# Performance work log

Hardware: AMD Instinct MI355X
Metric: run time of the kernel (lower is better)

## Reference

```python
"""One layer of a hybrid diffusion / flow-matching backbone over latent tokens with a context prefix.

Inputs:
  x     (BATCH, SEQ, D_MODEL)      noisy latent tokens (raster-flattened grid, row = t // GRID_W, col = t % GRID_W)
  c     (BATCH, D_MODEL)           per-sample conditioning vector (timestep + pooled condition)
  ctx   (BATCH, CTX_LEN, D_MODEL)  context token sequence (un-noised prefix, no grid)
  c_ctx (D_MODEL,)                 learned constant conditioning vector for context tokens
  + per-layer weights (stacked along a leading DEPTH axis)
Output:
  (BATCH, SEQ, D_MODEL) latent stream after DEPTH layers and a final RMSNorm.

Layer = [adaLN-modulated RMSNorm -> parallel token mixers (bidirectional S5 diagonal SSM + GLU,
short gated convolution) merged by per-channel sigmoid gates -> output projection -> gated residual]
then [adaLN-modulated RMSNorm -> gated MLP with 3x3 depthwise grid convolution -> gated residual].
"""
import math
import jax, jax.numpy as jnp
from jax import lax

D_MODEL = 1024
BATCH = 32
SEQ = 2048
DEPTH = 1

CTX_LEN = 256
GRID_W = 64
SSM_WIDTH = 512
SSM_GROUP = 16
SSM_GROUPS = SSM_WIDTH // SSM_GROUP
SSM_STATE = 64
DT_MIN = 1e-3
DT_MAX = 1e-1
SSM_C_STD = 0.5
SCONV_WIDTH = 512
SCONV_K = 3
FFN_HIDDEN = 2816
FFN_K = 3
N_BRANCH = 2
PROJ_COLS = SSM_WIDTH + 3 * SCONV_WIDTH + N_BRANCH * D_MODEL
N_MOD = 6
EPS = 1e-6


def rmsnorm(x, g):
    xf = x.astype(jnp.float32)
    r = lax.rsqrt(jnp.mean(xf * xf, axis=-1, keepdims=True) + EPS)
    return (xf * r).astype(x.dtype) * g


def modulate(h, shift, scale):
    return h * (1 + scale) + shift


def adaln(cond, w, b):
    m = jax.nn.silu(cond) @ w + b
    return jnp.split(m, N_MOD, axis=-1)


def s5_discretise(lam_re, lam_im, log_dt, b_re, b_im):
    lam = lax.complex(lam_re.astype(jnp.float32), lam_im.astype(jnp.float32))
    dt = jnp.exp(log_dt.astype(jnp.float32))[:, None]
    a_bar = jnp.exp(lam * dt)
    b = lax.complex(b_re.astype(jnp.float32), b_im.astype(jnp.float32))
    b_bar = ((a_bar - 1) / lam)[..., None] * b
    return a_bar, b_bar


def _lin_rec_combine(e1, e2):
    a1, b1 = e1
    a2, b2 = e2
    return a1 * a2, a2 * b1 + b2


def s5_states(u, a_bar, b_bar, init, reverse):
    uf = u.astype(jnp.float32)
    if reverse:
        uf = uf[:, ::-1]
    bu = jnp.einsum('blgh,gph->lbgp', uf.astype(jnp.complex64), b_bar)
    if init is not None:
        bu = bu.at[0].add(a_bar * init)
    a = jnp.broadcast_to(a_bar, (bu.shape[0], 1) + a_bar.shape)
    _, states = lax.associative_scan(_lin_rec_combine, (a, bu), axis=0)
    return states


def s5_readout(states, c_re, c_im, reverse):
    c = lax.complex(c_re.astype(jnp.float32), c_im.astype(jnp.float32))
    y = jnp.real(jnp.einsum('lbgp,ghp->blgh', states, c))
    return y[:, ::-1] if reverse else y


def s5_glu(y, w, b):
    z = jax.nn.gelu(y)
    return z * jax.nn.sigmoid(z @ w + b)


def s5_branch(u_lat, u_ctx, lam_re, lam_im, log_dt, b_re, b_im, c_re, c_im, d_skip, glu_w, glu_b, ctx_out):
    bsz, seq, _ = u_lat.shape
    ctx_len = u_ctx.shape[1]
    ul = u_lat.reshape(bsz, seq, SSM_GROUPS, SSM_GROUP)
    uc = u_ctx.reshape(bsz, ctx_len, SSM_GROUPS, SSM_GROUP)
    y_lat = d_skip * u_lat.astype(jnp.float32)
    y_ctx = d_skip * u_ctx.astype(jnp.float32) if ctx_out else None
    for direction in range(2):
        rev = direction == 1
        a_bar, b_bar = s5_discretise(lam_re[direction], lam_im[direction], log_dt[direction],
                                     b_re[direction], b_im[direction])
        s_ctx = s5_states(uc, a_bar, b_bar, None, rev)
        s_lat = s5_states(ul, a_bar, b_bar, s_ctx[-1], rev)
        y_lat = y_lat + s5_readout(s_lat, c_re[direction], c_im[direction], rev).reshape(bsz, seq, SSM_WIDTH)
        if ctx_out:
            y_ctx = y_ctx + s5_readout(s_ctx, c_re[direction], c_im[direction], rev).reshape(bsz, ctx_len, SSM_WIDTH)
    y_lat = s5_glu(y_lat, glu_w, glu_b).astype(u_lat.dtype)
    if ctx_out:
        y_ctx = s5_glu(y_ctx, glu_w, glu_b).astype(u_ctx.dtype)
    return y_lat, y_ctx


def depthwise_conv1d(x, w):
    return lax.conv_general_dilated(x, w[:, None, :], window_strides=(1,), padding='SAME',
                                    dimension_numbers=('NWC', 'WIO', 'NWC'),
                                    feature_group_count=x.shape[-1])


def depthwise_conv2d(x, w, rows, cols):
    bsz, seq, ch = x.shape
    y = lax.conv_general_dilated(x.reshape(bsz, rows, cols, ch), w[:, :, None, :],
                                 window_strides=(1, 1), padding='SAME',
                                 dimension_numbers=('NHWC', 'HWIO', 'NHWC'),
                                 feature_group_count=ch)
    return y.reshape(bsz, seq, ch)


def mixer_merge(p, y_a, sconv_w, proj_a, proj_b, w_out):
    o = SSM_WIDTH
    w = SCONV_WIDTH
    b_gate = p[..., o:o + w]
    c_gate = p[..., o + w:o + 2 * w]
    x_val = p[..., o + 2 * w:o + 3 * w]
    o2 = o + 3 * w
    gate_a = jax.nn.sigmoid(p[..., o2:o2 + D_MODEL])
    gate_b = jax.nn.sigmoid(p[..., o2 + D_MODEL:o2 + 2 * D_MODEL])
    y_b = b_gate * depthwise_conv1d(c_gate * x_val, sconv_w)
    merged = gate_a * (y_a @ proj_a) + gate_b * (y_b @ proj_b)
    return merged @ w_out


def conv_ffn(h, rows, cols, w_up, conv_w, w_down):
    u = depthwise_conv2d(h @ w_up, conv_w, rows, cols)
    a, v = jnp.split(u, 2, axis=-1)
    return (jax.nn.silu(a) * v) @ w_down


def setup_inputs(seed: int = 0) -> dict:
    key = jax.random.key(seed)
    ks = jax.random.split(key, 32)
    f32 = jnp.float32
    G, P, H = SSM_GROUPS, SSM_STATE, SSM_GROUP
    n_idx = jnp.arange(P, dtype=f32)
    lam_re = -0.5 + 0.01 * jax.random.normal(ks[8], (DEPTH, 2, G, P), f32)
    lam_im = math.pi * n_idx + 0.01 * jax.random.normal(ks[9], (DEPTH, 2, G, P), f32)
    log_dt = jax.random.uniform(ks[10], (DEPTH, 2, G), f32, math.log(DT_MIN), math.log(DT_MAX))
    return {
        'x': jax.random.normal(ks[0], (BATCH, SEQ, D_MODEL), f32),
        'c': jax.random.normal(ks[1], (BATCH, D_MODEL), f32),
        'ctx': jax.random.normal(ks[2], (BATCH, CTX_LEN, D_MODEL), f32),
        'c_ctx': jax.random.normal(ks[3], (D_MODEL,), f32),
        'mod_w': jax.random.normal(ks[4], (DEPTH, D_MODEL, N_MOD * D_MODEL), f32) * 0.5 * D_MODEL ** -0.5,
        'mod_b': 0.01 * jax.random.normal(ks[5], (DEPTH, N_MOD * D_MODEL), f32),
        'norm1_g': 1.0 + 0.02 * jax.random.normal(ks[6], (DEPTH, D_MODEL), f32),
        'norm2_g': 1.0 + 0.02 * jax.random.normal(ks[7], (DEPTH, D_MODEL), f32),
        'w_in': jax.random.normal(ks[11], (DEPTH, D_MODEL, PROJ_COLS), f32) * D_MODEL ** -0.5,
        'ssm_lambda_re': lam_re,
        'ssm_lambda_im': lam_im,
        'ssm_log_dt': log_dt,
        'ssm_b_re': jax.random.normal(ks[12], (DEPTH, 2, G, P, H), f32) * (2 * H) ** -0.5,
        'ssm_b_im': jax.random.normal(ks[13], (DEPTH, 2, G, P, H), f32) * (2 * H) ** -0.5,
        'ssm_c_re': jax.random.normal(ks[14], (DEPTH, 2, G, H, P), f32) * SSM_C_STD,
        'ssm_c_im': jax.random.normal(ks[15], (DEPTH, 2, G, H, P), f32) * SSM_C_STD,
        'ssm_d': jax.random.normal(ks[16], (DEPTH, SSM_WIDTH), f32),
        'ssm_glu_w': jax.random.normal(ks[17], (DEPTH, SSM_WIDTH, SSM_WIDTH), f32) * SSM_WIDTH ** -0.5,
        'ssm_glu_b': 0.01 * jax.random.normal(ks[18], (DEPTH, SSM_WIDTH), f32),
        'sconv_w': jax.random.normal(ks[19], (DEPTH, SCONV_K, SCONV_WIDTH), f32) * SCONV_K ** -0.5,
        'proj_a': jax.random.normal(ks[20], (DEPTH, SSM_WIDTH, D_MODEL), f32) * SSM_WIDTH ** -0.5,
        'proj_b': jax.random.normal(ks[21], (DEPTH, SCONV_WIDTH, D_MODEL), f32) * SCONV_WIDTH ** -0.5,
        'w_out': jax.random.normal(ks[22], (DEPTH, D_MODEL, D_MODEL), f32) * D_MODEL ** -0.5,
        'ffn_w_up': jax.random.normal(ks[23], (DEPTH, D_MODEL, 2 * FFN_HIDDEN), f32) * D_MODEL ** -0.5,
        'ffn_conv_w': jax.random.normal(ks[24], (DEPTH, FFN_K, FFN_K, 2 * FFN_HIDDEN), f32) / FFN_K,
        'ffn_w_down': jax.random.normal(ks[25], (DEPTH, FFN_HIDDEN, D_MODEL), f32) * FFN_HIDDEN ** -0.5,
        'final_g': 1.0 + 0.02 * jax.random.normal(ks[26], (D_MODEL,), f32),
    }


def reference(x, c, ctx, c_ctx, mod_w, mod_b, norm1_g, norm2_g, w_in, ssm_lambda_re, ssm_lambda_im,
              ssm_log_dt, ssm_b_re, ssm_b_im, ssm_c_re, ssm_c_im, ssm_d, ssm_glu_w, ssm_glu_b,
              sconv_w, proj_a, proj_b, w_out, ffn_w_up, ffn_conv_w, ffn_w_down, final_g):
    rows = x.shape[1] // GRID_W
    ctx_len = ctx.shape[1]
    for i in range(DEPTH):
        last = i == DEPTH - 1
        sh1, sc1, g1, sh2, sc2, g2 = adaln(c[:, None, :], mod_w[i], mod_b[i])
        csh1, csc1, cg1, csh2, csc2, cg2 = adaln(c_ctx[None, None, :], mod_w[i], mod_b[i])

        h = modulate(rmsnorm(x, norm1_g[i]), sh1, sc1)
        hc = modulate(rmsnorm(ctx, norm1_g[i]), csh1, csc1)
        p = h @ w_in[i]
        pc = hc @ (w_in[i][:, :SSM_WIDTH] if last else w_in[i])
        y_a, y_a_ctx = s5_branch(p[..., :SSM_WIDTH], pc[..., :SSM_WIDTH],
                                 ssm_lambda_re[i], ssm_lambda_im[i], ssm_log_dt[i],
                                 ssm_b_re[i], ssm_b_im[i], ssm_c_re[i], ssm_c_im[i],
                                 ssm_d[i], ssm_glu_w[i], ssm_glu_b[i], not last)
        x = x + g1 * mixer_merge(p, y_a, sconv_w[i], proj_a[i], proj_b[i], w_out[i])
        if not last:
            ctx = ctx + cg1 * mixer_merge(pc, y_a_ctx, sconv_w[i], proj_a[i], proj_b[i], w_out[i])

        h2 = modulate(rmsnorm(x, norm2_g[i]), sh2, sc2)
        x = x + g2 * conv_ffn(h2, rows, GRID_W, ffn_w_up[i], ffn_conv_w[i], ffn_w_down[i])
        if not last:
            hc2 = modulate(rmsnorm(ctx, norm2_g[i]), csh2, csc2)
            ctx = ctx + cg2 * conv_ffn(hc2, 1, ctx_len, ffn_w_up[i], ffn_conv_w[i], ffn_w_down[i])
    return rmsnorm(x, final_g)
```

## Files before the change

### kernel.hip

```cpp
#include <hip/hip_runtime.h>
#include <hip/hip_cooperative_groups.h>
#include <stdint.h>
#include <cstdio>
namespace cg = cooperative_groups;

#ifndef MK_ONE_LAUNCH
#define MK_ONE_LAUNCH 1
#endif
#ifndef OPT_MASK
#define OPT_MASK 0xFF
#endif

typedef unsigned short bf16_t;
typedef float f32x4 __attribute__((ext_vector_type(4)));
typedef float f32x2 __attribute__((ext_vector_type(2)));
typedef unsigned u32x4 __attribute__((ext_vector_type(4)));
typedef unsigned u32x2 __attribute__((ext_vector_type(2)));
typedef short bf16x8 __attribute__((ext_vector_type(8)));
#define LAS __attribute__((address_space(3)))

constexpr int D = 1024, NB = 32, SEQ = 2048, CTXL = 256;
constexpr int M = NB * SEQ;
constexpr int MC = NB * CTXL;
constexpr int PCOLS = 4096, SW = 512, NG = 32, GH = 16, PS = 64;
constexpr int FH = 2816, F2 = 5632;
constexpr int TCH = 64;
constexpr int NCL = SEQ / TCH;
constexpr int NCC = CTXL / TCH;
constexpr int AGK = TCH * GH + 4 * PS;
constexpr int AGR = NB * NCL + NB * NCC;
constexpr int PW = PCOLS - SW;
constexpr int HALF_ROWS = M / 2;
constexpr float EPS = 1e-6f;

constexpr size_t MiB = 1ull << 20;
constexpr size_t WS_CTL = 0;
constexpr size_t WS_MOD = 64 * 1024;
constexpr size_t WS_BIASUP = 1 * MiB;
constexpr size_t WS_SS1 = 2 * MiB;
constexpr size_t WS_SS2 = 2 * MiB + 256 * 1024;
constexpr size_t CTL_ZERO_BYTES = 3 * MiB;
constexpr size_t WS_WIN = 4 * MiB;
constexpr size_t WS_WGLU = 12 * MiB;
constexpr size_t WS_WPA = 13 * MiB;
constexpr size_t WS_WPB = 14 * MiB;
constexpr size_t WS_WOUT = 15 * MiB;
constexpr size_t WS_WUP = 17 * MiB;
constexpr size_t WS_WDOWN = 28 * MiB;
constexpr size_t WS_OP = 34 * MiB;
constexpr size_t WS_WE = 114 * MiB;
constexpr size_t WS_P = 130 * MiB;
constexpr size_t WS_H = 578 * MiB;
constexpr size_t WS_AG = 722 * MiB;
constexpr size_t WS_E = 812 * MiB;
constexpr size_t WS_YBR = 850 * MiB;
constexpr size_t WS_Z = 914 * MiB;
constexpr size_t WS_YA = 578 * MiB;
constexpr size_t WS_MERGED = 722 * MiB;
constexpr size_t WS_X1S = 130 * MiB;
constexpr size_t WS_UP = 258 * MiB;
constexpr size_t WS_ACT = 610 * MiB;
constexpr size_t WS_KT = 1016 * MiB;
constexpr size_t WS_APW = 1020 * MiB;
constexpr size_t WS_NEED = 1024 * MiB;

__device__ __forceinline__ float bf2f(bf16_t v) { return __uint_as_float(((unsigned)v) << 16); }
__device__ __forceinline__ bf16_t f2bf(float f) { unsigned u = __float_as_uint(f); return (bf16_t)((u + 0x7fffu + ((u >> 16) & 1u)) >> 16); }
__device__ __forceinline__ float sigmoidf_(float x) { return 1.f / (1.f + __expf(-x)); }
__device__ __forceinline__ float siluf_(float x) { return x * sigmoidf_(x); }
__device__ __forceinline__ float gelu_tanh(float x) { const float k = 0.7978845608028654f; return 0.5f * x * (1.f + tanhf(k * (x + 0.044715f * x * x * x))); }
__device__ __forceinline__ float wave_sum(float v) {
#pragma unroll
    for (int o = 1; o < 64; o <<= 1) v += __shfl_xor(v, o);
    return v;
}
__device__ __forceinline__ float fsig(float x) { return __builtin_amdgcn_rcpf(1.f + __builtin_amdgcn_exp2f(-1.4426950408889634f * x)); }
__device__ __forceinline__ float fgelu(float x) { const float y = 1.5957691216057308f * (x + 0.044715f * x * x * x); return x * fsig(y); }
__device__ __forceinline__ unsigned cvt_pk_bf16(float lo, float hi) { unsigned r; asm volatile("v_cvt_pk_bf16_f32 %0, %1, %2" : "=v"(r) : "v"(lo), "v"(hi)); return r; }
__device__ __forceinline__ u32x4 pack8(const f32x4 a, const f32x4 b) { u32x4 w; w.x = cvt_pk_bf16(a[0], a[1]); w.y = cvt_pk_bf16(a[2], a[3]); w.z = cvt_pk_bf16(b[0], b[1]); w.w = cvt_pk_bf16(b[2], b[3]); return w; }
__device__ __forceinline__ void unpack8(const u32x4 w, f32x4& a, f32x4& b) {
    a[0] = __uint_as_float(w.x << 16); a[1] = __uint_as_float(w.x & 0xffff0000u); a[2] = __uint_as_float(w.y << 16); a[3] = __uint_as_float(w.y & 0xffff0000u);
    b[0] = __uint_as_float(w.z << 16); b[1] = __uint_as_float(w.z & 0xffff0000u); b[2] = __uint_as_float(w.w << 16); b[3] = __uint_as_float(w.w & 0xffff0000u); }

__device__ __forceinline__ void ssm_disc(float lr, float li, float dt, float& ar, float& ai, float& qr, float& qi) {
    const float ex = expf(lr * dt); float sn, cs; sincosf(li * dt, &sn, &cs);
    ar = ex * cs; ai = ex * sn;
    float sh, chh; sincosf(0.5f * li * dt, &sh, &chh);
    const float xr = expm1f(lr * dt) * cs - 2.f * sh * sh, xi = ex * sn;
    const float den = lr * lr + li * li;
    qr = (xr * lr + xi * li) / den; qi = (xi * lr - xr * li) / den;
}
__device__ __forceinline__ void ssm_apow(float lr, float li, float dt, float k, float& pr, float& pi) {
    const float ex = expf(lr * dt * k); float sn, cs; sincosf(li * dt * k, &sn, &cs); pr = ex * cs; pi = ex * sn;
}

__global__ void k_mod(const float* c, const float* c_ctx, const float* mod_w, const float* mod_b, float* MOD) {
    int n = blockIdx.x * blockDim.x + threadIdx.x; int r = blockIdx.y;
    if (n >= 6 * D) return;
    const float* cond = r < NB ? c + (size_t)r * D : c_ctx;
    float acc = 0.f;
    for (int k = 0; k < D; ++k) acc += siluf_(cond[k]) * mod_w[(size_t)k * 6 * D + n];
    MOD[(size_t)r * 6 * D + n] = acc + mod_b[n];
}
__global__ void k_norm1(const float* x, const float* ctx, const float* g, const float* MOD, bf16_t* H) {
    int row = blockIdx.x * (blockDim.x / 64) + (threadIdx.x >> 6); int lane = threadIdx.x & 63;
    if (row >= M + MC) return;
    const float* xr; int mr;
    if (row < M) { xr = x + (size_t)row * D; mr = row / SEQ; } else { xr = ctx + (size_t)(row - M) * D; mr = NB; }
    const float* sh = MOD + (size_t)mr * 6 * D; const float* sc = sh + D;
    float ss = 0.f;
    for (int k = lane; k < D; k += 64) { float v = xr[k]; ss += v * v; }
    ss = wave_sum(ss);
    float r = rsqrtf(ss / D + EPS);
    for (int k = lane; k < D; k += 64) H[(size_t)row * D + k] = f2bf(xr[k] * r * g[k] * (1.f + sc[k]) + sh[k]);
}
template <class Epi>
__global__ void __launch_bounds__(256) k_gemm(const bf16_t* A, int lda, const float* W, int ldw, int K, Epi epi) {
    __shared__ float As[16][65];
    __shared__ float Ws[16][64];
    const int tx = threadIdx.x & 15, ty = threadIdx.x >> 4;
    const int m0 = blockIdx.y * 64, n0 = blockIdx.x * 64;
    float acc[4][4];
#pragma unroll
    for (int i = 0; i < 4; ++i)
#pragma unroll
        for (int j = 0; j < 4; ++j) acc[i][j] = 0.f;
    for (int k0 = 0; k0 < K; k0 += 16) {
#pragma unroll
        for (int i = 0; i < 4; ++i) { int idx = threadIdx.x + i * 256; int r = idx >> 4, kk = idx & 15; As[kk][r] = bf2f(A[(size_t)(m0 + r) * lda + k0 + kk]); }
#pragma unroll
        for (int i = 0; i < 4; ++i) { int idx = threadIdx.x + i * 256; int kk = idx >> 6, cc = idx & 63; Ws[kk][cc] = W[(size_t)(k0 + kk) * ldw + n0 + cc]; }
        __syncthreads();
#pragma unroll
        for (int kk = 0; kk < 16; ++kk) {
            float a[4], b[4];
#pragma unroll
            for (int i = 0; i < 4; ++i) a[i] = As[kk][ty * 4 + i];
#pragma unroll
            for (int j = 0; j < 4; ++j) b[j] = Ws[kk][tx * 4 + j];
#pragma unroll
            for (int i = 0; i < 4; ++i)
#pragma unroll
                for (int j = 0; j < 4; ++j) acc[i][j] += a[i] * b[j];
        }
        __syncthreads();
    }
#pragma unroll
    for (int i = 0; i < 4; ++i)
#pragma unroll
        for (int j = 0; j < 4; ++j) epi(m0 + ty * 4 + i, n0 + tx * 4 + j, acc[i][j]);
}
struct EpiIn {
    bf16_t* AG; bf16_t* P;
    __device__ void operator()(int m, int n, float v) const {
        if (n < SW) { int b = m / SEQ, t = m % SEQ, g = n / GH, h = n % GH;
            AG[((size_t)g * AGR + b * NCL + t / TCH) * AGK + (t % TCH) * GH + h] = f2bf(v); }
        else P[(size_t)m * PW + (n - SW)] = f2bf(n >= 2048 ? sigmoidf_(v) : v);
    }
};
struct EpiInCtx {
    bf16_t* AG;
    __device__ void operator()(int m, int n, float v) const {
        int b = m / CTXL, t = m % CTXL, g = n / GH, h = n % GH;
        AG[((size_t)g * AGR + NB * NCL + b * NCC + t / TCH) * AGK + (t % TCH) * GH + h] = f2bf(v);
    }
};
struct EpiGluN { const bf16_t* Z; const float* bias; bf16_t* YA;
    __device__ void operator()(int m, int n, float v) const { float z = bf2f(Z[(size_t)m * SW + n]); YA[(size_t)m * SW + n] = f2bf(z * sigmoidf_(v + bias[n])); } };
struct EpiProjAN { const bf16_t* P; bf16_t* MG;
    __device__ void operator()(int m, int n, float v) const { float ga = bf2f(P[(size_t)m * PW + 1536 + n]); MG[(size_t)m * D + n] = f2bf(ga * v); } };
struct EpiProjBN { const bf16_t* P; bf16_t* MG;
    __device__ void operator()(int m, int n, float v) const { float gb = bf2f(P[(size_t)m * PW + 2560 + n]); MG[(size_t)m * D + n] = f2bf(bf2f(MG[(size_t)m * D + n]) + gb * v); } };
struct EpiOutN { const float* x; const float* MOD; const float* n2g; float* X1; bf16_t* X1S;
    __device__ void operator()(int m, int n, float v) const { int b = m / SEQ; const float* md = MOD + (size_t)b * 6 * D;
        float x1 = x[(size_t)m * D + n] + md[2 * D + n] * v; X1[(size_t)m * D + n] = x1;
        X1S[(size_t)m * D + n] = f2bf(x1 * n2g[n] * (1.f + md[4 * D + n])); } };
struct EpiUpN { const float* SS1; const float* BIASUP; bf16_t* UP; int row0; int pad;
    __device__ void operator()(int m, int n, float v) const { int mg = row0 + m; int b = mg / SEQ;
        float r = rsqrtf(SS1[mg] / D + EPS); UP[(size_t)m * F2 + n] = f2bf(v * r + BIASUP[(size_t)b * F2 + n]); } };
struct EpiDownN { const float* MOD; float* X; int row0; int pad;
    __device__ void operator()(int m, int n, float v) const { int mg = row0 + m; int b = mg / SEQ;
        X[(size_t)mg * D + n] += MOD[(size_t)b * 6 * D + 5 * D + n] * v; } };

__global__ void __launch_bounds__(64) k_ssm(const bf16_t* AG, const float* lam_re, const float* lam_im, const float* log_dt,
                                           const float* b_re, const float* b_im, const float* c_re, const float* c_im, const float* dsk,
                                           float* YF, bf16_t* Z) {
    const int b = blockIdx.x, g = blockIdx.y, p = threadIdx.x;
    float* yf = YF + ((size_t)(b * NG + g) * SEQ) * GH;
    for (int dir = 0; dir < 2; ++dir) {
        const float lr = lam_re[(dir * NG + g) * PS + p], li = lam_im[(dir * NG + g) * PS + p];
        const float dt = expf(log_dt[dir * NG + g]);
        float ar, ai, qr, qi; ssm_disc(lr, li, dt, ar, ai, qr, qi);
        float br[GH], bi[GH], cr[GH], ci[GH];
#pragma unroll
        for (int h = 0; h < GH; ++h) {
            const float tr = b_re[(((size_t)dir * NG + g) * PS + p) * GH + h], ti = b_im[(((size_t)dir * NG + g) * PS + p) * GH + h];
            br[h] = qr * tr - qi * ti; bi[h] = qr * ti + qi * tr;
            cr[h] = c_re[(((size_t)dir * NG + g) * GH + h) * PS + p]; ci[h] = c_im[(((size_t)dir * NG + g) * GH + h) * PS + p];
        }
        float sr = 0.f, si = 0.f;
        for (int n = 0; n < CTXL + SEQ; ++n) {
            const bf16_t* up; int t = 0; bool lat;
            if (n < CTXL) { int j = dir == 0 ? n : CTXL - 1 - n; lat = false;
                up = AG + ((size_t)g * AGR + NB * NCL + b * NCC + j / TCH) * AGK + (j % TCH) * GH; }
            else { t = dir == 0 ? n - CTXL : SEQ - 1 - (n - CTXL); lat = true;
                up = AG + ((size_t)g * AGR + b * NCL + t / TCH) * AGK + (t % TCH) * GH; }
            float u[GH];
#pragma unroll
            for (int h = 0; h < GH; ++h) u[h] = bf2f(up[h]);
            float bur = 0.f, bui = 0.f;
#pragma unroll
            for (int h = 0; h < GH; ++h) { bur += br[h] * u[h]; bui += bi[h] * u[h]; }
            const float nr = ar * sr - ai * si + bur, ni = ar * si + ai * sr + bui; sr = nr; si = ni;
            if (lat) {
                float mine = 0.f;
#pragma unroll
                for (int h = 0; h < GH; ++h) { float v = wave_sum(cr[h] * sr - ci[h] * si); if (p == h) mine = v; }
                if (p < GH) {
                    if (dir == 0) yf[(size_t)t * GH + p] = mine;
                    else { float uu = 0.f;
#pragma unroll
                        for (int h = 0; h < GH; ++h) if (p == h) uu = u[h];
                        float y = dsk[g * GH + p] * uu + yf[(size_t)t * GH + p] + mine;
                        Z[((size_t)b * SEQ + t) * SW + g * GH + p] = f2bf(gelu_tanh(y)); }
                }
            }
        }
    }
}
__global__ void k_ybr(const bf16_t* P, const float* sw, bf16_t* YBR) {
    size_t idx = (size_t)blockIdx.x * blockDim.x + threadIdx.x; if (idx >= (size_t)M * SW) return;
    int m = (int)(idx / SW), ch = (int)(idx % SW); int t = m % SEQ;
    float acc = 0.f;
#pragma unroll
    for (int k = 0; k < 3; ++k) { int tt = t + k - 1; if (tt < 0 || tt >= SEQ) continue; size_t mm = (size_t)(m + k - 1);
        acc += sw[k * SW + ch] * bf2f(P[mm * PW + 512 + ch]) * bf2f(P[mm * PW + 1024 + ch]); }
    YBR[idx] = f2bf(bf2f(P[(size_t)m * PW + ch]) * acc);
}
__global__ void k_rowss(const float* X, float* SS) {
    int row = blockIdx.x * (blockDim.x / 64) + (threadIdx.x >> 6); int lane = threadIdx.x & 63; if (row >= M) return;
    float ss = 0.f; for (int k = lane; k < D; k += 64) { float v = X[(size_t)row * D + k]; ss += v * v; }
    ss = wave_sum(ss); if (lane == 0) SS[row] = ss;
}
__global__ void k_biasup(const float* MOD, const float* wup, float* BIASUP) {
    int n = blockIdx.x * blockDim.x + threadIdx.x; int b = blockIdx.y; if (n >= F2) return;
    const float* sh2 = MOD + (size_t)b * 6 * D + 3 * D; float acc = 0.f;
    for (int k = 0; k < D; ++k) acc += sh2[k] * wup[(size_t)k * F2 + n];
    BIASUP[(size_t)b * F2 + n] = acc;
}
__global__ void k_conv(const bf16_t* UP, const float* cw, bf16_t* ACT) {
    size_t idx = (size_t)blockIdx.x * blockDim.x + threadIdx.x; if (idx >= (size_t)HALF_ROWS * FH) return;
    int m = (int)(idx / FH), j = (int)(idx % FH); int t = m % SEQ; int r = t / 64, c = t % 64;
    float a = 0.f, v = 0.f;
#pragma unroll
    for (int ky = 0; ky < 3; ++ky)
#pragma unroll
        for (int kx = 0; kx < 3; ++kx) { int rr = r + ky - 1, cc = c + kx - 1; if (rr < 0 || rr >= 32 || cc < 0 || cc >= 64) continue;
            size_t mm = (size_t)(m + (ky - 1) * 64 + (kx - 1));
            a += cw[(ky * 3 + kx) * F2 + j] * bf2f(UP[mm * F2 + j]); v += cw[(ky * 3 + kx) * F2 + FH + j] * bf2f(UP[mm * F2 + FH + j]); }
    ACT[idx] = f2bf(siluf_(a) * v);
}
__global__ void k_final(float* X, const float* fg) {
    int row = blockIdx.x * (blockDim.x / 64) + (threadIdx.x >> 6); int lane = threadIdx.x & 63; if (row >= M) return;
    float* xr = X + (size_t)row * D; float ss = 0.f;
    for (int k = lane; k < D; k += 64) { float v = xr[k]; ss += v * v; }
    ss = wave_sum(ss); float r = rsqrtf(ss / D + EPS);
    for (int k = lane; k < D; k += 64) xr[k] = xr[k] * r * fg[k];
}

namespace pg8 {
constexpr int BM = 256, BK = 64, HALF = 128, HTB = HALF * BK * 2, STAGE_BYTES = 8 * HTB, NXCD = 8, WGM = 8;
__host__ __device__ __forceinline__ int lds_byte(int r, int c) { const int st = (r >> 4) * 2 + (c >> 5), rr = r & 15, cc = c & 31, ob = rr * 64 + cc * 2; return st * 1024 + (ob ^ (((ob >> 9) & 1) << 5)); }
__host__ __device__ __forceinline__ void stage_rc(int b, int& R, int& C) { const int st = b / 1024, sb = b % 1024, swz = sb ^ (((sb >> 9) & 1) << 5); R = (st >> 1) * 16 + swz / 64; C = (st & 1) * 32 + (swz % 64) / 2; }
__host__ __device__ __forceinline__ int perm32(int rho) { const int n = rho >> 4, i = rho & 15; return 8 * (i >> 2) + 4 * n + (i & 3); }

struct Unit { const char* A; const char* B; int pm, pn, z; };

struct PlainSched {
    const char* A; const char* B; size_t a_tile, b_tile; int nM, nN, nwg, G, c, z;
    __device__ void init(const void* A_, int lda, const void* B_, int ldb, int Mr, int N, int G_, int c_, int z_) {
        A = (const char*)A_; B = (const char*)B_; a_tile = (size_t)BM * lda * 2; b_tile = (size_t)BM * ldb * 2; nM = Mr / BM; nN = N / BM; nwg = nM * nN; G = G_; c = c_; z = z_; }
    __device__ bool next(int i, Unit& u) const {
        const long L = (long)i * G + c; if (L >= nwg) return false;
        int wgid = (int)L; { const int q = nwg / NXCD, r = nwg % NXCD, xcd = wgid % NXCD, off = wgid / NXCD; wgid = (xcd < r ? xcd * (q + 1) : r * (q + 1) + (xcd - r) * q) + off; }
        const int nig = WGM * nN, gid = wgid / nig, fm = gid * WGM, gsz = (nM - fm) < WGM ? (nM - fm) : WGM;
        u.pm = fm + ((wgid % nig) % gsz); u.pn = (wgid % nig) / gsz; u.z = z;
        u.A = A + (size_t)u.pm * a_tile; u.B = B + (size_t)u.pn * b_tile; return true;
    }
};
struct BatchSched {
    const char* A; const char* B; size_t a_tile, b_tile, a_z, b_z; int nM, nN, per_z, zpx, gpx, x, j;
    __device__ void init(const void* A_, int lda, size_t a_z_, const void* B_, int ldb, size_t b_z_, int nM_, int nN_, int nZ, int G, int c) {
        A = (const char*)A_; B = (const char*)B_; a_tile = (size_t)BM * lda * 2; b_tile = (size_t)BM * ldb * 2; a_z = a_z_; b_z = b_z_;
        nM = nM_; nN = nN_; per_z = nM_ * nN_; zpx = nZ / NXCD; gpx = G / NXCD; x = c % NXCD; j = c / NXCD; }
    __device__ bool next(int i, Unit& u) const {
        const int q = i * gpx + j; if (j >= gpx || q >= zpx * per_z) return false;
        const int z = x * zpx + q / per_z, r = q % per_z; u.pm = r % nM; u.pn = r / nM; u.z = z;
        u.A = A + (size_t)z * a_z + (size_t)u.pm * a_tile; u.B = B + (size_t)z * b_z + (size_t)u.pn * b_tile; return true;
    }
};

template <class Epi, class Sched>
__device__ __forceinline__ void gemm_phase(LAS unsigned char* lds, const int K, const int lda, const int ldb, const Sched& S, const Epi& E) {
    const int tid = threadIdx.x, wid = __builtin_amdgcn_readfirstlane(tid >> 6), lane = tid & 63, wr = wid >> 2, wc = wid & 3, fr = lane & 15, fq = lane >> 4;
    const int nt = K / BK;
    unsigned voffA[2], voffB[2];
#pragma unroll
    for (int i = 0; i < 2; ++i) { int R, C; stage_rc(tid * 16 + i * 8192, R, C); const int Rb = Epi::PERM ? ((R & ~31) + perm32(R & 31)) : R;
        voffA[i] = (unsigned)(R * lda + C) * 2u; voffB[i] = (unsigned)(Rb * ldb + C) * 2u; }
    const size_t kstep = (size_t)(BK * 2);
    const size_t hstepA = (size_t)HALF * lda * 2, hstepB = (size_t)HALF * ldb * 2;
    const unsigned ldsw = (unsigned)wid * 1024u;
    const int aoff = lds_byte(wr * 64 + fr, fq * 8), boff = lds_byte(wc * 32 + fr, fq * 8);
#define PG8_SA(b, h) (((b) * 2 + (h)) * HTB)
#define PG8_SB(b, h) ((4 + (b) * 2 + (h)) * HTB)
#define PG8_STAGE(bufoff, gbase, voff) do { _Pragma("unroll") for (int _i = 0; _i < 2; ++_i) \
        __builtin_amdgcn_global_load_lds((const unsigned*)((const char*)(gbase) + (voff)[_i]), (LAS unsigned*)(lds + (bufoff) + ldsw + _i * 8192), 16, 0, 0); } while (0)
#define PG8_LDA(dst, b, h) do { _Pragma("unroll") for (int m = 0; m < 4; ++m) _Pragma("unroll") for (int k = 0; k < 2; ++k) dst[m][k] = *(const LAS bf16x8*)(lds + PG8_SA(b, h) + aoff + m * 2048 + k * 1024); } while (0)
#define PG8_LDB(dst, b, h) do { _Pragma("unroll") for (int n = 0; n < 2; ++n) _Pragma("unroll") for (int k = 0; k < 2; ++k) dst[n][k] = *(const LAS bf16x8*)(lds + PG8_SB(b, h) + boff + n * 2048 + k * 1024); } while (0)
#define PG8_MMA(ai, bj, At, Bt) do { __builtin_amdgcn_s_setprio(1); _Pragma("unroll") for (int m = 0; m < 4; ++m) _Pragma("unroll") for (int n = 0; n < 2; ++n) _Pragma("unroll") for (int k = 0; k < 2; ++k) \
        acc[ai][bj][m][n] = __builtin_amdgcn_mfma_f32_16x16x32_bf16(Bt[n][k], At[m][k], acc[ai][bj][m][n], 0, 0, 0); __builtin_amdgcn_s_setprio(0); } while (0)
#define PG8_WAIT_V(n) asm volatile("s_waitcnt vmcnt(" #n ")" ::: "memory")
#define PG8_WAIT_L(n) asm volatile("s_waitcnt lgkmcnt(" #n ")" ::: "memory")
#define PG8_BAR __builtin_amdgcn_s_barrier()
#define PG8_SCHED __builtin_amdgcn_sched_barrier(0)
    Unit cur, nxt; int ui = 0;
    if (!S.next(0, cur)) return;
    f32x4 acc[2][2][4][2];
#pragma unroll
    for (int a = 0; a < 2; ++a)
#pragma unroll
        for (int b = 0; b < 2; ++b)
#pragma unroll
            for (int m = 0; m < 4; ++m)
#pragma unroll
                for (int n = 0; n < 2; ++n) acc[a][b][m][n] = (f32x4){0.f, 0.f, 0.f, 0.f};
    bf16x8 At[4][2], B0[2][2], B1[2][2];
    const char* cA = cur.A; const char* cB = cur.B;
    PG8_STAGE(PG8_SB(0, 0), cB, voffB); PG8_STAGE(PG8_SB(0, 1), cB + hstepB, voffB); PG8_STAGE(PG8_SA(0, 0), cA, voffA); PG8_STAGE(PG8_SA(0, 1), cA + hstepA, voffA);
    if (wr == 1) PG8_BAR;
    PG8_WAIT_V(2); PG8_BAR;
    PG8_STAGE(PG8_SB(1, 0), cB + kstep, voffB); PG8_STAGE(PG8_SA(1, 0), cA + kstep, voffA); PG8_STAGE(PG8_SB(1, 1), cB + hstepB + kstep, voffB);
    PG8_WAIT_V(6); PG8_BAR;
    for (;;) {
        const bool has_next = S.next(ui + 1, nxt);
        const char* nA = has_next ? nxt.A : cA; const char* nB = has_next ? nxt.B : cB;
        for (int t = 0; t < nt; t += 2) {
            const bool last = (t == nt - 2);
            const char* a1 = cA + (size_t)(t + 1) * kstep;
            const char* a2 = last ? nA : cA + (size_t)(t + 2) * kstep; const char* b2 = last ? nB : cB + (size_t)(t + 2) * kstep;
            const char* a3 = a2 + kstep; const char* b3 = b2 + kstep;
            PG8_LDB(B0, 0, 0); PG8_LDB(B1, 0, 1); PG8_SCHED; PG8_LDA(At, 0, 0); PG8_STAGE(PG8_SA(1, 1), a1 + hstepA, voffA);
            PG8_WAIT_V(8); PG8_WAIT_L(0); PG8_BAR; PG8_MMA(0, 0, At, B0); PG8_MMA(0, 1, At, B1); PG8_BAR; PG8_SCHED;
            PG8_LDA(At, 0, 1); PG8_STAGE(PG8_SB(0, 0), b2, voffB); PG8_STAGE(PG8_SB(0, 1), b2 + hstepB, voffB); PG8_STAGE(PG8_SA(0, 0), a2, voffA);
            PG8_WAIT_V(8); PG8_WAIT_L(0); PG8_BAR; PG8_MMA(1, 0, At, B0); PG8_MMA(1, 1, At, B1); PG8_BAR; PG8_SCHED;
            PG8_LDB(B0, 1, 0); PG8_LDB(B1, 1, 1); PG8_SCHED; PG8_LDA(At, 1, 0); PG8_STAGE(PG8_SA(0, 1), a2 + hstepA, voffA);
            PG8_WAIT_V(8); PG8_WAIT_L(0); PG8_BAR; PG8_MMA(0, 0, At, B0); PG8_MMA(0, 1, At, B1); PG8_BAR; PG8_SCHED;
            PG8_LDA(At, 1, 1); PG8_STAGE(PG8_SB(1, 0), b3, voffB); PG8_STAGE(PG8_SB(1, 1), b3 + hstepB, voffB); PG8_STAGE(PG8_SA(1, 0), a3, voffA);
            PG8_WAIT_V(8); PG8_WAIT_L(0); PG8_BAR; PG8_MMA(1, 0, At, B0); PG8_MMA(1, 1, At, B1); PG8_BAR; PG8_SCHED;
        }
        if (wr == 0) PG8_BAR;
        E(acc, cur, wr, wc, fr, fq);
        if (!has_next) break;
#pragma unroll
        for (int a = 0; a < 2; ++a)
#pragma unroll
            for (int b = 0; b < 2; ++b)
#pragma unroll
                for (int m = 0; m < 4; ++m)
#pragma unroll
                    for (int n = 0; n < 2; ++n) acc[a][b][m][n] = (f32x4){0.f, 0.f, 0.f, 0.f};
        cur = nxt; cA = nA; cB = nB; ++ui;
        if (wr == 1) PG8_BAR;
    }
    PG8_WAIT_V(0);
    PG8_BAR;
#undef PG8_SA
#undef PG8_SB
#undef PG8_STAGE
#undef PG8_LDA
#undef PG8_LDB
#undef PG8_MMA
#undef PG8_WAIT_V
#undef PG8_WAIT_L
#undef PG8_BAR
#undef PG8_SCHED
}
}
using pg8::Unit;

#define EPI_ROWS(...) _Pragma("unroll") for (int ai = 0; ai < 2; ++ai) _Pragma("unroll") for (int m = 0; m < 4; ++m) { const int row = u.pm * 256 + ai * 128 + wr * 64 + m * 16 + fr; __VA_ARGS__ }
#define EPI_COLS(...) _Pragma("unroll") for (int bj = 0; bj < 2; ++bj) { const int col0 = u.pn * 256 + bj * 128 + wc * 32 + 8 * fq; const f32x4 v0 = acc[ai][bj][m][0], v1 = acc[ai][bj][m][1]; __VA_ARGS__ }

struct EpiGemm1 {
    static constexpr bool PERM = true;
    bf16_t* AG; bf16_t* P;
    __device__ __forceinline__ void operator()(const f32x4 (&acc)[2][2][4][2], const Unit& u, int wr, int wc, int fr, int fq) const {
        EPI_ROWS(
            EPI_COLS(
                if (u.pn < 2) {
                    const int g = col0 >> 4, hf = (col0 >> 3) & 1; size_t arow;
                    if (u.z == 0) { const int b = row >> 11, t = row & 2047; arow = (size_t)g * AGR + b * NCL + (t >> 6); }
                    else { const int b = row >> 8, t = row & 255; arow = (size_t)g * AGR + NB * NCL + b * NCC + (t >> 6); }
                    *(u32x4*)(AG + arow * AGK + (row & 63) * GH + hf * 8) = pack8(v0, v1);
                } else {
                    f32x4 a = v0, b = v1;
                    if (u.pn >= 8) {
_Pragma("unroll")
                        for (int e = 0; e < 4; ++e) { a[e] = fsig(a[e]); b[e] = fsig(b[e]); } }
                    *(u32x4*)(P + (size_t)row * PW + (col0 - SW)) = pack8(a, b);
                }
            )
        )
    }
};
struct EpiE {
    static constexpr bool PERM = true;
    float* E;
    __device__ __forceinline__ void operator()(const f32x4 (&acc)[2][2][4][2], const Unit& u, int wr, int wc, int fr, int fq) const {
        EPI_ROWS(
            if (row < AGR) {
                EPI_COLS( float* dst = E + ((size_t)u.z * AGR + row) * 256 + col0; *(f32x4*)dst = v0; *(f32x4*)(dst + 4) = v1; )
            }
        )
    }
};
struct EpiY {
    static constexpr bool PERM = true;
    bf16_t* Z;
    __device__ __forceinline__ void operator()(const f32x4 (&acc)[2][2][4][2], const Unit& u, int wr, int wc, int fr, int fq) const {
        EPI_ROWS(
            const int b = row >> 5; const int c = row & 31;
            EPI_COLS(
                const int i = col0 >> 4, hf = (col0 >> 3) & 1; f32x4 a, bb;
_Pragma("unroll")
                for (int e = 0; e < 4; ++e) { a[e] = fgelu(v0[e]); bb[e] = fgelu(v1[e]); }
                *(u32x4*)(Z + ((size_t)b * SEQ + c * TCH + i) * SW + u.z * GH + hf * 8) = pack8(a, bb);
            )
        )
    }
};
struct EpiGlu {
    static constexpr bool PERM = true;
    const bf16_t* Z; const float* bias; bf16_t* YA;
    __device__ __forceinline__ void operator()(const f32x4 (&acc)[2][2][4][2], const Unit& u, int wr, int wc, int fr, int fq) const {
        f32x4 bv[2][2];
#pragma unroll
        for (int bj = 0; bj < 2; ++bj) { const int col0 = u.pn * 256 + bj * 128 + wc * 32 + 8 * fq; bv[bj][0] = *(const f32x4*)(bias + col0); bv[bj][1] = *(const f32x4*)(bias + col0 + 4); }
        EPI_ROWS(
            EPI_COLS(
                const u32x4 zw = *(const u32x4*)(Z + (size_t)row * SW + col0); f32x4 z0, z1; unpack8(zw, z0, z1); f32x4 a, b;
_Pragma("unroll")
                for (int e = 0; e < 4; ++e) { a[e] = z0[e] * fsig(v0[e] + bv[bj][0][e]); b[e] = z1[e] * fsig(v1[e] + bv[bj][1][e]); }
                *(u32x4*)(YA + (size_t)row * SW + col0) = pack8(a, b);
            )
            if (m & 1) asm volatile("" ::: "memory");
        )
    }
};
template <bool SECOND> struct EpiProj {
    static constexpr bool PERM = true;
    const bf16_t* P; bf16_t* MG;
    __device__ __forceinline__ void operator()(const f32x4 (&acc)[2][2][4][2], const Unit& u, int wr, int wc, int fr, int fq) const {
        EPI_ROWS(
            EPI_COLS(
                const u32x4 gw = *(const u32x4*)(P + (size_t)row * PW + (SECOND ? 2560 : 1536) + col0); f32x4 g0, g1; unpack8(gw, g0, g1);
                f32x4 a = g0 * v0, b = g1 * v1;
                if (SECOND) { const u32x4 ow = *(const u32x4*)(MG + (size_t)row * D + col0); f32x4 o0, o1; unpack8(ow, o0, o1); a += o0; b += o1; }
                *(u32x4*)(MG + (size_t)row * D + col0) = pack8(a, b);
            )
            if (m & 1) asm volatile("" ::: "memory");
        )
    }
};
struct EpiOut {
    static constexpr bool PERM = true;
    const float* x; const float* MOD; const float* n2g; float* X1; bf16_t* X1S; float* SS1;
    __device__ __forceinline__ void operator()(const f32x4 (&acc)[2][2][4][2], const Unit& u, int wr, int wc, int fr, int fq) const {
        const float* md = MOD + (size_t)(u.pm >> 3) * 6 * D;
        f32x4 g1v[2][2], fac[2][2];
#pragma unroll
        for (int bj = 0; bj < 2; ++bj)
#pragma unroll
            for (int n = 0; n < 2; ++n) { const int col = u.pn * 256 + bj * 128 + wc * 32 + 8 * fq + 4 * n;
                g1v[bj][n] = *(const f32x4*)(md + 2 * D + col); fac[bj][n] = *(const f32x4*)(n2g + col) * (*(const f32x4*)(md + 4 * D + col) + 1.f); }
        EPI_ROWS(
            float ss = 0.f;
            EPI_COLS(
                const size_t off = (size_t)row * D + col0;
                const f32x4 a = *(const f32x4*)(x + off) + g1v[bj][0] * v0, b = *(const f32x4*)(x + off + 4) + g1v[bj][1] * v1;
                *(f32x4*)(X1 + off) = a; *(f32x4*)(X1 + off + 4) = b;
                ss += (a[0] * a[0] + a[1] * a[1]) + (a[2] * a[2] + a[3] * a[3]) + (b[0] * b[0] + b[1] * b[1]) + (b[2] * b[2] + b[3] * b[3]);
                *(u32x4*)(X1S + off) = pack8(a * fac[bj][0], b * fac[bj][1]);
            )
            ss += __shfl_xor(ss, 16); ss += __shfl_xor(ss, 32);
            if (fq == 0) unsafeAtomicAdd(SS1 + row, ss);
            if (m & 1) asm volatile("" ::: "memory");
        )
    }
};
struct EpiUp {
    static constexpr bool PERM = true;
    const float* SS1; const float* BIASUP; bf16_t* UP; int row0;
    __device__ __forceinline__ void operator()(const f32x4 (&acc)[2][2][4][2], const Unit& u, int wr, int wc, int fr, int fq) const {
        const float* bu = BIASUP + (size_t)((row0 >> 11) + (u.pm >> 3)) * F2;
        f32x4 bv[2][2];
#pragma unroll
        for (int bj = 0; bj < 2; ++bj) { const int col0 = u.pn * 256 + bj * 128 + wc * 32 + 8 * fq; bv[bj][0] = *(const f32x4*)(bu + col0); bv[bj][1] = *(const f32x4*)(bu + col0 + 4); }
        EPI_ROWS(
            const float rs = rsqrtf(SS1[row0 + row] * (1.f / D) + EPS);
            EPI_COLS( *(u32x4*)(UP + (size_t)row * F2 + col0) = pack8(v0 * rs + bv[bj][0], v1 * rs + bv[bj][1]); )
        )
    }
};
struct EpiDown {
    static constexpr bool PERM = true;
    const float* MOD; float* X; float* SS2; int row0;
    __device__ __forceinline__ void operator()(const f32x4 (&acc)[2][2][4][2], const Unit& u, int wr, int wc, int fr, int fq) const {
        const float* md = MOD + (size_t)((row0 >> 11) + (u.pm >> 3)) * 6 * D + 5 * D;
        f32x4 g2v[2][2];
#pragma unroll
        for (int bj = 0; bj < 2; ++bj) { const int col0 = u.pn * 256 + bj * 128 + wc * 32 + 8 * fq; g2v[bj][0] = *(const f32x4*)(md + col0); g2v[bj][1] = *(const f32x4*)(md + col0 + 4); }
        EPI_ROWS(
            float ss = 0.f;
            EPI_COLS(
                const size_t off = (size_t)(row0 + row) * D + col0;
                const f32x4 a = *(const f32x4*)(X + off) + g2v[bj][0] * v0, b = *(const f32x4*)(X + off + 4) + g2v[bj][1] * v1;
                *(f32x4*)(X + off) = a; *(f32x4*)(X + off + 4) = b;
                ss += (a[0] * a[0] + a[1] * a[1]) + (a[2] * a[2] + a[3] * a[3]) + (b[0] * b[0] + b[1] * b[1]) + (b[2] * b[2] + b[3] * b[3]);
            )
            ss += __shfl_xor(ss, 16); ss += __shfl_xor(ss, 32);
            if (fq == 0) unsafeAtomicAdd(SS2 + row0 + row, ss);
            if (m & 1) asm volatile("" ::: "memory");
        )
    }
};

constexpr int NWAVES = 8, NTHREADS = 512;
constexpr int LDS_BYTES = 147456;
#define LDS_WAIT() asm volatile("s_waitcnt lgkmcnt(0)" ::: "memory")

enum Phase { PH_PRO = 0, PH_NORM1, PH_GEMM1, PH_SSME, PH_SCAN, PH_SSMY, PH_GLU, PH_PROJ, PH_OUT, PH_UP0, PH_CONV0, PH_DOWN0UP1, PH_CONV1, PH_DOWN1, PH_FINAL, PH_COUNT };

struct Args { const float* in[27]; float* out; unsigned char* ws; int ph_lo, ph_hi; };

__device__ __forceinline__ void transpose_item(const float* W, int K, int N, bf16_t* WT, LAS float* scr, int item, int lane) {
    const int nblk = N / 32, kb = item / nblk, nb = item % nblk, k0 = 64 * kb, n0 = 32 * nb;
#pragma unroll 8
    for (int i = 0; i < 32; ++i) { const int kk = 2 * i + (lane >> 5); scr[kk * 33 + (lane & 31)] = W[(size_t)(k0 + kk) * N + n0 + (lane & 31)]; }
    LDS_WAIT(); asm volatile("" ::: "memory");
    const int c = lane & 7;
#pragma unroll
    for (int j = 0; j < 4; ++j) { const int n = (lane >> 3) + 8 * j; const LAS float* s = scr + (8 * c) * 33 + n;
        u32x4 o; o.x = cvt_pk_bf16(s[0 * 33], s[1 * 33]); o.y = cvt_pk_bf16(s[2 * 33], s[3 * 33]); o.z = cvt_pk_bf16(s[4 * 33], s[5 * 33]); o.w = cvt_pk_bf16(s[6 * 33], s[7 * 33]);
        *(u32x4*)(WT + (size_t)(n0 + n) * K + k0 + 8 * c) = o; }
    LDS_WAIT(); asm volatile("" ::: "memory");
}
template <int R, bool SILU, class RowPtr>
__device__ __forceinline__ void gemv_task(LAS float* scr, const RowPtr& rp, const float* W, int ldw, int n0, int k0, int nk, float* OUT, int ldo, const float* bias, int lane) {
    float acc[R];
#pragma unroll
    for (int r = 0; r < R; ++r) acc[r] = 0.f;
    const int n = n0 + lane;
    for (int ks = 0; ks < nk; ks += 64) {
#pragma unroll
        for (int r = 0; r < R; ++r) { float v = rp(r)[k0 + ks + lane]; if (SILU) v = v * fsig(v); scr[lane * 36 + r] = v; }
        LDS_WAIT(); asm volatile("" ::: "memory");
#pragma unroll 4
        for (int kk = 0; kk < 64; ++kk) { const float w = W[(size_t)(k0 + ks + kk) * ldw + n];
#pragma unroll
            for (int r = 0; r < R; ++r) acc[r] += scr[kk * 36 + r] * w; }
        LDS_WAIT(); asm volatile("" ::: "memory");
    }
    const float bz = (bias && k0 == 0) ? bias[n] : 0.f;
#pragma unroll
    for (int r = 0; r < R; ++r) unsafeAtomicAdd(OUT + (size_t)r * ldo + n, acc[r] + bz);
}
struct ModRows { const float* c; const float* c_ctx; __device__ __forceinline__ const float* operator()(int r) const { return r < NB ? c + (size_t)r * D : c_ctx; } };
struct Sh2Rows { const float* MOD; __device__ __forceinline__ const float* operator()(int r) const { return MOD + (size_t)r * 6 * D + 3 * D; } };

__global__ void __launch_bounds__(NTHREADS, 2) mega(Args a) {
    extern __shared__ __attribute__((aligned(16))) unsigned char lds_raw[];
    LAS unsigned char* lds = (LAS unsigned char*)lds_raw;
    cg::grid_group grid = cg::this_grid();
    const int tid = threadIdx.x, lane = tid & 63, wave = __builtin_amdgcn_readfirstlane(tid >> 6);
    const int G = gridDim.x, bx = blockIdx.x;
    const int gw = bx * NWAVES + wave, NGW = G * NWAVES;
    const int gt = bx * NTHREADS + tid, NGT = G * NTHREADS;
    unsigned char* ws = a.ws;
    const float* x = a.in[0]; const float* cvec = a.in[1]; const float* ctx = a.in[2]; const float* c_ctx = a.in[3];
    const float* mod_w = a.in[4]; const float* mod_b = a.in[5]; const float* n1g = a.in[6]; const float* n2g = a.in[7];
    const float* w_in = a.in[8]; const float* lam_re = a.in[9]; const float* lam_im = a.in[10]; const float* log_dt = a.in[11];
    const float* b_re = a.in[12]; const float* b_im = a.in[13]; const float* c_re = a.in[14]; const float* c_im = a.in[15];
    const float* ssm_d = a.in[16]; const float* glu_w = a.in[17]; const float* glu_b = a.in[18]; const float* sconv_w = a.in[19];
    const float* proj_a = a.in[20]; const float* proj_b = a.in[21]; const float* w_out = a.in[22]; const float* w_up = a.in[23];
    const float* conv_w = a.in[24]; const float* w_down = a.in[25]; const float* final_g = a.in[26];
    float* out = a.out;
    float* MOD = (float*)(ws + WS_MOD); float* BIASUP = (float*)(ws + WS_BIASUP); float* SS1 = (float*)(ws + WS_SS1); float* SS2 = (float*)(ws + WS_SS2);
    bf16_t* WIN = (bf16_t*)(ws + WS_WIN); bf16_t* WGLU = (bf16_t*)(ws + WS_WGLU); bf16_t* WPA = (bf16_t*)(ws + WS_WPA); bf16_t* WPB = (bf16_t*)(ws + WS_WPB);
    bf16_t* WOUT = (bf16_t*)(ws + WS_WOUT); bf16_t* WUP = (bf16_t*)(ws + WS_WUP); bf16_t* WDOWN = (bf16_t*)(ws + WS_WDOWN);
    bf16_t* OP = (bf16_t*)(ws + WS_OP); bf16_t* WE = (bf16_t*)(ws + WS_WE);
    bf16_t* P = (bf16_t*)(ws + WS_P); bf16_t* H = (bf16_t*)(ws + WS_H); bf16_t* AG = (bf16_t*)(ws + WS_AG); float* E = (float*)(ws + WS_E);
    bf16_t* YBR = (bf16_t*)(ws + WS_YBR); bf16_t* Z = (bf16_t*)(ws + WS_Z); bf16_t* YA = (bf16_t*)(ws + WS_YA); bf16_t* MG = (bf16_t*)(ws + WS_MERGED);
    bf16_t* X1S = (bf16_t*)(ws + WS_X1S); bf16_t* UP = (bf16_t*)(ws + WS_UP); bf16_t* ACT = (bf16_t*)(ws + WS_ACT);
    float* KT = (float*)(ws + WS_KT); f32x2* APW = (f32x2*)(ws + WS_APW);
    LAS float* wscr = (LAS float*)(lds + wave * 16384);

    const int lo = a.ph_lo, hi = a.ph_hi;
#define IN(k) (lo <= (k) && (k) < hi)
#define SEAM(k) do { if (IN(k) && IN((k) + 1)) grid.sync(); } while (0)

    if (IN(PH_PRO)) {
        for (int i = gt; i < NG * 2 * 65 * PS; i += NGT) {
            const int p = i & 63, e = (i >> 6) % 65, gd = i / (65 * 64), dir = gd & 1, g = gd >> 1;
            const float dt = expf(log_dt[dir * NG + g]); float pr, pi;
            ssm_apow(lam_re[(dir * NG + g) * PS + p], lam_im[(dir * NG + g) * PS + p], dt, (float)e, pr, pi);
            APW[i] = (f32x2){pr, pi};
        }
        for (int task = bx; task < NG * 8; task += G) {
            const int g = task >> 3, ts = task & 7;
            LAS f32x2* s_apw = (LAS f32x2*)lds;
            LAS f32x2* s_bb = (LAS f32x2*)(lds + 8192);
            LAS f32x2* s_cc = (LAS f32x2*)(lds + 8192 + 16384);
            for (int i = tid; i < 1024; i += NTHREADS) { const int dir = i >> 9, tt = (i >> 6) & 7, p = i & 63; const float dt = expf(log_dt[dir * NG + g]); float pr, pi;
                ssm_apow(lam_re[(dir * NG + g) * PS + p], lam_im[(dir * NG + g) * PS + p], dt, (float)(ts * 8 + tt), pr, pi); s_apw[i] = (f32x2){pr, pi}; }
            for (int i = tid; i < 2048; i += NTHREADS) { const int dir = i >> 10, p = (i >> 4) & 63, hp = i & 15; const float dt = expf(log_dt[dir * NG + g]); float ar, ai, qr, qi;
                ssm_disc(lam_re[(dir * NG + g) * PS + p], lam_im[(dir * NG + g) * PS + p], dt, ar, ai, qr, qi);
                const size_t bi = (((size_t)dir * NG + g) * PS + p) * GH + hp; const float tr = b_re[bi], ti = b_im[bi];
                s_bb[i] = (f32x2){qr * tr - qi * ti, qr * ti + qi * tr}; }
            for (int i = tid; i < 2048; i += NTHREADS) { const int dir = i >> 10, h = (i >> 6) & 15, p = i & 63; const size_t ci = (((size_t)dir * NG + g) * GH + h) * PS + p;
                s_cc[i] = (f32x2){c_re[ci], c_im[ci]}; }
            __syncthreads();
#pragma unroll 1
            for (int e = 0; e < 8; ++e) { const int o = tid + NTHREADS * e; const int dir = o >> 11, tt = (o >> 8) & 7, h = (o >> 4) & 15, hp = o & 15;
                float s = 0.f;
                for (int p = 0; p < PS; ++p) { const f32x2 cc = s_cc[(dir * 16 + h) * 64 + p], aw = s_apw[(dir * 8 + tt) * 64 + p], bb = s_bb[(dir * 64 + p) * 16 + hp];
                    const float car = cc.x * aw.x - cc.y * aw.y, cai = cc.x * aw.y + cc.y * aw.x; s += car * bb.x - cai * bb.y; }
                KT[((((size_t)g * 2 + dir) * 64 + ts * 8 + tt) * 16 + h) * 16 + hp] = s; }
            __syncthreads();
        }
        {
            constexpr int I_IN = (D / 64) * (PCOLS / 32), I_GLU = (SW / 64) * (SW / 32), I_PA = (SW / 64) * (D / 32), I_OUT = (D / 64) * (D / 32), I_UP = (D / 64) * (F2 / 32), I_DN = (FH / 64) * (D / 32);
            constexpr int NITEMS = I_IN + I_GLU + 2 * I_PA + I_OUT + I_UP + I_DN;
            for (int it = gw; it < NITEMS; it += NGW) {
                int r = it;
                if (r < I_IN) { transpose_item(w_in, D, PCOLS, WIN, wscr, r, lane); continue; } r -= I_IN;
                if (r < I_GLU) { transpose_item(glu_w, SW, SW, WGLU, wscr, r, lane); continue; } r -= I_GLU;
                if (r < I_PA) { transpose_item(proj_a, SW, D, WPA, wscr, r, lane); continue; } r -= I_PA;
                if (r < I_PA) { transpose_item(proj_b, SW, D, WPB, wscr, r, lane); continue; } r -= I_PA;
                if (r < I_OUT) { transpose_item(w_out, D, D, WOUT, wscr, r, lane); continue; } r -= I_OUT;
                if (r < I_UP) { transpose_item(w_up, D, F2, WUP, wscr, r, lane); continue; } r -= I_UP;
                transpose_item(w_down, FH, D, WDOWN, wscr, r, lane);
            }
        }
        {
            const ModRows rp{cvec, c_ctx};
            for (int task = NGW - 1 - gw; task < (6 * D / 64) * 4; task += NGW) { const int cb = task >> 2, ks = task & 3;
                gemv_task<NB + 1, true>(wscr, rp, mod_w, 6 * D, cb * 64, ks * 256, 256, MOD, 6 * D, mod_b, lane); }
        }
    }
    SEAM(PH_PRO);

    if (IN(PH_NORM1)) {
        for (int task = gw; task < NG * 256; task += NGW) {
            const int g = task >> 8, n = task & 255, dir = n >> 7, ri = (n >> 6) & 1, p = n & 63;
            const int j = lane, e = dir ? j : 63 - j;
            const f32x2 pw = APW[(((size_t)g * 2 + dir) * 65 + e) * 64 + p];
            const float dt = expf(log_dt[dir * NG + g]); float ar, ai, qr, qi;
            ssm_disc(lam_re[(dir * NG + g) * PS + p], lam_im[(dir * NG + g) * PS + p], dt, ar, ai, qr, qi);
            const float wr_ = pw.x * qr - pw.y * qi, wi_ = pw.x * qi + pw.y * qr;
            const float* br = b_re + (((size_t)dir * NG + g) * PS + p) * GH; const float* bi = b_im + (((size_t)dir * NG + g) * PS + p) * GH;
            float v[16];
#pragma unroll
            for (int hp = 0; hp < 16; ++hp) v[hp] = ri ? (wr_ * bi[hp] + wi_ * br[hp]) : (wr_ * br[hp] - wi_ * bi[hp]);
            bf16_t* dst = WE + ((size_t)g * 256 + n) * 1024 + j * 16;
            u32x4 w0, w1; w0.x = cvt_pk_bf16(v[0], v[1]); w0.y = cvt_pk_bf16(v[2], v[3]); w0.z = cvt_pk_bf16(v[4], v[5]); w0.w = cvt_pk_bf16(v[6], v[7]);
            w1.x = cvt_pk_bf16(v[8], v[9]); w1.y = cvt_pk_bf16(v[10], v[11]); w1.z = cvt_pk_bf16(v[12], v[13]); w1.w = cvt_pk_bf16(v[14], v[15]);
            *(u32x4*)dst = w0; *(u32x4*)(dst + 8) = w1;
        }
        for (int task = gw; task < NG * 1024; task += NGW) {
            const int g = task >> 10, n = task & 1023, i = n >> 4, h = n & 15;
            bf16_t* dst = OP + ((size_t)g * 1024 + n) * AGK;
            const float* kt0 = KT + (((size_t)g * 2 + 0) * 64) * 256 + h * 16; const float* kt1 = KT + (((size_t)g * 2 + 1) * 64) * 256 + h * 16;
#pragma unroll
            for (int pass = 0; pass < 2; ++pass) { const int ch = lane + 64 * pass, j = ch >> 1, hh = (ch & 1) * 8;
                f32x4 a, b;
                if (j < i) { const float* s = kt0 + (size_t)(i - j) * 256 + hh; a = *(const f32x4*)s; b = *(const f32x4*)(s + 4); }
                else if (j > i) { const float* s = kt1 + (size_t)(j - i) * 256 + hh; a = *(const f32x4*)s; b = *(const f32x4*)(s + 4); }
                else { const float* s0 = kt0 + hh; const float* s1 = kt1 + hh; a = *(const f32x4*)s0 + *(const f32x4*)s1; b = *(const f32x4*)(s0 + 4) + *(const f32x4*)(s1 + 4);
                    const float dd = ssm_d[g * GH + h];
#pragma unroll
                    for (int e = 0; e < 4; ++e) { if (hh + e == h) a[e] += dd; if (hh + 4 + e == h) b[e] += dd; } }
                *(u32x4*)(dst + ch * 8) = pack8(a, b); }
            if (lane < 32) { const int kk0 = lane * 8, dir = kk0 >> 7, ri = (kk0 >> 6) & 1, p0 = kk0 & 63; const int e = dir ? 64 - i : i + 1;
                const f32x2* pw = APW + (((size_t)g * 2 + dir) * 65 + e) * 64 + p0; const size_t ci = (((size_t)dir * NG + g) * GH + h) * PS + p0;
                float v[8];
#pragma unroll
                for (int q = 0; q < 8; ++q) { const f32x2 w = pw[q]; const float cr = c_re[ci + q], cim = c_im[ci + q]; v[q] = ri ? -(cr * w.y + cim * w.x) : (cr * w.x - cim * w.y); }
                u32x4 o; o.x = cvt_pk_bf16(v[0], v[1]); o.y = cvt_pk_bf16(v[2], v[3]); o.z = cvt_pk_bf16(v[4], v[5]); o.w = cvt_pk_bf16(v[6], v[7]);
                *(u32x4*)(dst + 1024 + kk0) = o; }
        }
        {
            const Sh2Rows rp{MOD};
            for (int task = NGW - 1 - gw; task < (F2 / 64) * 4; task += NGW) { const int cb = task >> 2, ks = task & 3;
                gemv_task<NB, false>(wscr, rp, w_up, F2, cb * 64, ks * 256, 256, BIASUP, F2, nullptr, lane); }
        }
        for (int row = gw; row < M + MC; row += NGW) {
            const float* xr; int mr;
            if (row < M) { xr = x + (size_t)row * D; mr = row >> 11; } else { xr = ctx + (size_t)(row - M) * D; mr = NB; }
            const float* sh = MOD + (size_t)mr * 6 * D; const float* sc = sh + D;
            f32x4 v[4]; float ss = 0.f;
#pragma unroll
            for (int jq = 0; jq < 4; ++jq) { v[jq] = *(const f32x4*)(xr + 4 * lane + 256 * jq); ss += (v[jq][0] * v[jq][0] + v[jq][1] * v[jq][1]) + (v[jq][2] * v[jq][2] + v[jq][3] * v[jq][3]); }
            ss = wave_sum(ss); const float r = rsqrtf(ss * (1.f / D) + EPS);
#pragma unroll
            for (int jq = 0; jq < 4; ++jq) { const int col = 4 * lane + 256 * jq;
                const f32x4 o = v[jq] * r * *(const f32x4*)(n1g + col) * (*(const f32x4*)(sc + col) + 1.f) + *(const f32x4*)(sh + col);
                u32x2 w; w.x = cvt_pk_bf16(o[0], o[1]); w.y = cvt_pk_bf16(o[2], o[3]); *(u32x2*)(H + (size_t)row * D + col) = w; }
        }
    }
    SEAM(PH_NORM1);

    if (IN(PH_GEMM1)) {
        const EpiGemm1 Ep{AG, P};
        { pg8::PlainSched S; S.init(H, D, WIN, D, M, PCOLS, G, bx, 0); pg8::gemm_phase(lds, D, D, D, S, Ep); }
        { pg8::PlainSched S; S.init(H + (size_t)M * D, D, WIN, D, MC, SW, G, bx, 1); pg8::gemm_phase(lds, D, D, D, S, Ep); }
    }
    SEAM(PH_GEMM1);

    if (IN(PH_SSME)) {
        { pg8::BatchSched S; S.init(AG, AGK, (size_t)AGR * AGK * 2, WE, 1024, (size_t)256 * 1024 * 2, 5, 1, NG, G, bx); pg8::gemm_phase(lds, 1024, AGK, 1024, S, EpiE{E}); }
        {
            const int q = gt & 63; f32x4 w[3][2];
#pragma unroll
            for (int k = 0; k < 3; ++k) { w[k][0] = *(const f32x4*)(sconv_w + k * SW + q * 8); w[k][1] = *(const f32x4*)(sconv_w + k * SW + q * 8 + 4); }
            for (int m = gt >> 6; m < M; m += NGT >> 6) {
                const int t = m & 2047; f32x4 s0 = {0.f, 0.f, 0.f, 0.f}, s1 = {0.f, 0.f, 0.f, 0.f};
#pragma unroll
                for (int k = 0; k < 3; ++k) { const int tt = t + k - 1; if (tt < 0 || tt >= SEQ) continue; const bf16_t* pr = P + (size_t)(m + k - 1) * PW + q * 8;
                    f32x4 c0, c1, x0, x1; unpack8(*(const u32x4*)(pr + 512), c0, c1); unpack8(*(const u32x4*)(pr + 1024), x0, x1);
                    s0 += w[k][0] * (c0 * x0); s1 += w[k][1] * (c1 * x1); }
                f32x4 g0, g1; unpack8(*(const u32x4*)(P + (size_t)m * PW + q * 8), g0, g1);
                *(u32x4*)(YBR + (size_t)m * SW + q * 8) = pack8(g0 * s0, g1 * s1);
            }
        }
    }
    SEAM(PH_SSME);

    if (IN(PH_SCAN)) {
        for (int idx = gt; idx < NB * NG * 2 * PS; idx += NGT) {
            const int p = idx & 63, dir = (idx >> 6) & 1, g = (idx >> 7) & 31, b = idx >> 12;
            const f32x2 aT = APW[(((size_t)g * 2 + dir) * 65 + 64) * 64 + p];
            const float* Eg = E + (size_t)g * AGR * 256 + dir * 128 + p;
            bf16_t* Sg = AG + (size_t)g * AGR * AGK + 1024 + dir * 128 + p;
            float sr = 0.f, si = 0.f;
            for (int cc = 0; cc < NCC; ++cc) { const int c = dir ? NCC - 1 - cc : cc; const int row = NB * NCL + b * NCC + c;
                const float er = Eg[(size_t)row * 256], ei = Eg[(size_t)row * 256 + 64];
                const float nr = aT.x * sr - aT.y * si + er, ni = aT.x * si + aT.y * sr + ei; sr = nr; si = ni; }
            for (int cc = 0; cc < NCL; ++cc) { const int c = dir ? NCL - 1 - cc : cc; const int row = b * NCL + c;
                Sg[(size_t)row * AGK] = f2bf(sr); Sg[(size_t)row * AGK + 64] = f2bf(si);
                const float er = Eg[(size_t)row * 256], ei = Eg[(size_t)row * 256 + 64];
                const float nr = aT.x * sr - aT.y * si + er, ni = aT.x * si + aT.y * sr + ei; sr = nr; si = ni; }
        }
    }
    SEAM(PH_SCAN);

    if (IN(PH_SSMY)) {
        pg8::BatchSched S; S.init(AG, AGK, (size_t)AGR * AGK * 2, OP, AGK, (size_t)1024 * AGK * 2, 4, 4, NG, G, bx); pg8::gemm_phase(lds, AGK, AGK, AGK, S, EpiY{Z});
    }
    SEAM(PH_SSMY);

    if (IN(PH_GLU)) { pg8::PlainSched S; S.init(Z, SW, WGLU, SW, M, SW, G, bx, 0); pg8::gemm_phase(lds, SW, SW, SW, S, EpiGlu{Z, glu_b, YA}); }
    SEAM(PH_GLU);

    if (IN(PH_PROJ)) {
        { pg8::PlainSched S; S.init(YA, SW, WPA, SW, M, D, G, bx, 0); pg8::gemm_phase(lds, SW, SW, SW, S, EpiProj<false>{P, MG}); }
        { pg8::PlainSched S; S.init(YBR, SW, WPB, SW, M, D, G, bx, 0); pg8::gemm_phase(lds, SW, SW, SW, S, EpiProj<true>{P, MG}); }
    }
    SEAM(PH_PROJ);

    if (IN(PH_OUT)) { pg8::PlainSched S; S.init(MG, D, WOUT, D, M, D, G, bx, 0); pg8::gemm_phase(lds, D, D, D, S, EpiOut{x, MOD, n2g, out, X1S, SS1}); }
    SEAM(PH_OUT);

#define CONV_PHASE() do { \
        for (int item = bx; item < (HALF_ROWS / SEQ) * 11 * 8; item += G) { \
            const int cgp = item & 7, chg = (item >> 3) % 11, b = item / 88; \
            const int chunk = chg * 64 + lane, c = cgp * 8 + wave, ch = chunk * 4; \
            f32x4 wa[9], wv[9]; \
            _Pragma("unroll") for (int k = 0; k < 9; ++k) { wa[k] = *(const f32x4*)(conv_w + k * F2 + ch); wv[k] = *(const f32x4*)(conv_w + k * F2 + FH + ch); } \
            const bf16_t* base = UP + ((size_t)b * SEQ + c) * F2 + ch; \
            f32x4 A[3][3], V[3][3]; \
            _Pragma("unroll") for (int rr = 0; rr < 3; ++rr) _Pragma("unroll") for (int kx = 0; kx < 3; ++kx) { A[rr][kx] = (f32x4){0.f, 0.f, 0.f, 0.f}; V[rr][kx] = (f32x4){0.f, 0.f, 0.f, 0.f}; } \
            _Pragma("unroll") for (int kx = 0; kx < 3; ++kx) { const int cc = c + kx - 1; if (cc >= 0 && cc < 64) { const bf16_t* s = base + (ptrdiff_t)(kx - 1) * F2; \
                const u32x2 ua = *(const u32x2*)s, uv = *(const u32x2*)(s + FH); \
                A[2][kx] = (f32x4){__uint_as_float(ua.x << 16), __uint_as_float(ua.x & 0xffff0000u), __uint_as_float(ua.y << 16), __uint_as_float(ua.y & 0xffff0000u)}; \
                V[2][kx] = (f32x4){__uint_as_float(uv.x << 16), __uint_as_float(uv.x & 0xffff0000u), __uint_as_float(uv.y << 16), __uint_as_float(uv.y & 0xffff0000u)}; } } \
            for (int r = 0; r < 32; ++r) { \
                _Pragma("unroll") for (int kx = 0; kx < 3; ++kx) { A[0][kx] = A[1][kx]; A[1][kx] = A[2][kx]; V[0][kx] = V[1][kx]; V[1][kx] = V[2][kx]; A[2][kx] = (f32x4){0.f, 0.f, 0.f, 0.f}; V[2][kx] = (f32x4){0.f, 0.f, 0.f, 0.f}; } \
                if (r < 31) { _Pragma("unroll") for (int kx = 0; kx < 3; ++kx) { const int cc = c + kx - 1; if (cc >= 0 && cc < 64) { const bf16_t* s = base + ((ptrdiff_t)(r + 1) * 64 + (kx - 1)) * F2; \
                    const u32x2 ua = *(const u32x2*)s, uv = *(const u32x2*)(s + FH); \
                    A[2][kx] = (f32x4){__uint_as_float(ua.x << 16), __uint_as_float(ua.x & 0xffff0000u), __uint_as_float(ua.y << 16), __uint_as_float(ua.y & 0xffff0000u)}; \
                    V[2][kx] = (f32x4){__uint_as_float(uv.x << 16), __uint_as_float(uv.x & 0xffff0000u), __uint_as_float(uv.y << 16), __uint_as_float(uv.y & 0xffff0000u)}; } } } \
                f32x4 sa = {0.f, 0.f, 0.f, 0.f}, sv = {0.f, 0.f, 0.f, 0.f}; \
                _Pragma("unroll") for (int ky = 0; ky < 3; ++ky) _Pragma("unroll") for (int kx = 0; kx < 3; ++kx) { sa += wa[ky * 3 + kx] * A[ky][kx]; sv += wv[ky * 3 + kx] * V[ky][kx]; } \
                f32x4 o; _Pragma("unroll") for (int e = 0; e < 4; ++e) o[e] = sa[e] * fsig(sa[e]) * sv[e]; \
                u32x2 w; w.x = cvt_pk_bf16(o[0], o[1]); w.y = cvt_pk_bf16(o[2], o[3]); \
                *(u32x2*)(ACT + ((size_t)b * SEQ + r * 64 + c) * FH + ch) = w; \
            } \
        } } while (0)

    if (IN(PH_UP0)) { pg8::PlainSched S; S.init(X1S, D, WUP, D, HALF_ROWS, F2, G, bx, 0); pg8::gemm_phase(lds, D, D, D, S, EpiUp{SS1, BIASUP, UP, 0}); }
    SEAM(PH_UP0);
    if (IN(PH_CONV0)) CONV_PHASE();
    SEAM(PH_CONV0);
    if (IN(PH_DOWN0UP1)) {
        { pg8::PlainSched S; S.init(ACT, FH, WDOWN, FH, HALF_ROWS, D, G, bx, 0); pg8::gemm_phase(lds, FH, FH, FH, S, EpiDown{MOD, out, SS2, 0}); }
        { pg8::PlainSched S; S.init(X1S + (size_t)HALF_ROWS * D, D, WUP, D, HALF_ROWS, F2, G, bx, 0); pg8::gemm_phase(lds, D, D, D, S, EpiUp{SS1, BIASUP, UP, HALF_ROWS}); }
    }
    SEAM(PH_DOWN0UP1);
    if (IN(PH_CONV1)) CONV_PHASE();
    SEAM(PH_CONV1);
    if (IN(PH_DOWN1)) { pg8::PlainSched S; S.init(ACT, FH, WDOWN, FH, HALF_ROWS, D, G, bx, 0); pg8::gemm_phase(lds, FH, FH, FH, S, EpiDown{MOD, out, SS2, HALF_ROWS}); }
    SEAM(PH_DOWN1);

    if (IN(PH_FINAL)) {
        const int cq = gt & 255; const f32x4 fg = *(const f32x4*)(final_g + cq * 4);
        for (int row = gt >> 8; row < M; row += NGT >> 8) {
            const float rs = rsqrtf(SS2[row] * (1.f / D) + EPS); f32x4* p4 = (f32x4*)(out + (size_t)row * D + cq * 4); *p4 = *p4 * rs * fg; }
    }
}

extern "C" void kernel_launch(void* const* d_in, const int* in_sizes, int n_in, void* d_out, int out_size, void* d_ws, size_t ws_size, hipStream_t stream) {
    static int grid = 0;
    if (grid == 0) {
        if (n_in != 27 || ws_size < WS_NEED || out_size != M * D) { fprintf(stderr, "kernel_launch: bad args n_in=%d ws=%zu out=%d\n", n_in, ws_size, out_size); grid = -1; return; }
        int dev = 0, cus = 0, per_cu = 0;
        if (hipGetDevice(&dev) != hipSuccess || hipDeviceGetAttribute(&cus, hipDeviceAttributeMultiprocessorCount, dev) != hipSuccess) { grid = -1; return; }
        if (hipFuncSetAttribute((const void*)mega, hipFuncAttributeMaxDynamicSharedMemorySize, LDS_BYTES) != hipSuccess) { fprintf(stderr, "kernel_launch: hipFuncSetAttribute failed\n"); grid = -1; return; }
        if (hipOccupancyMaxActiveBlocksPerMultiprocessor(&per_cu, (const void*)mega, NTHREADS, LDS_BYTES) != hipSuccess || per_cu < 1) { fprintf(stderr, "kernel_launch: occupancy query says %d\n", per_cu); (void)hipGetLastError(); grid = -1; return; }
        grid = cus;
        if (grid % 8 != 0) { fprintf(stderr, "kernel_launch: CU count %d not a multiple of 8\n", grid); grid = -1; return; }
    }
    if (grid < 0) return;
    const float* x = (const float*)d_in[0]; const float* c = (const float*)d_in[1]; const float* ctx = (const float*)d_in[2]; const float* c_ctx = (const float*)d_in[3];
    const float* mod_w = (const float*)d_in[4]; const float* mod_b = (const float*)d_in[5]; const float* n1g = (const float*)d_in[6]; const float* n2g = (const float*)d_in[7];
    const float* w_in = (const float*)d_in[8]; const float* lam_re = (const float*)d_in[9]; const float* lam_im = (const float*)d_in[10]; const float* log_dt = (const float*)d_in[11];
    const float* b_re = (const float*)d_in[12]; const float* b_im = (const float*)d_in[13]; const float* c_re = (const float*)d_in[14]; const float* c_im = (const float*)d_in[15];
    const float* ssm_d = (const float*)d_in[16]; const float* glu_w = (const float*)d_in[17]; const float* glu_b = (const float*)d_in[18]; const float* sconv_w = (const float*)d_in[19];
    const float* proj_a = (const float*)d_in[20]; const float* proj_b = (const float*)d_in[21]; const float* w_out = (const float*)d_in[22]; const float* w_up = (const float*)d_in[23];
    const float* conv_w = (const float*)d_in[24]; const float* w_down = (const float*)d_in[25]; const float* final_g = (const float*)d_in[26];
    unsigned char* ws = (unsigned char*)d_ws; float* out = (float*)d_out;
    float* MOD = (float*)(ws + WS_MOD); float* BIASUP = (float*)(ws + WS_BIASUP); float* SS1 = (float*)(ws + WS_SS1); float* SS2 = (float*)(ws + WS_SS2);
    bf16_t* P = (bf16_t*)(ws + WS_P); bf16_t* H = (bf16_t*)(ws + WS_H); bf16_t* AG = (bf16_t*)(ws + WS_AG);
    bf16_t* YBR = (bf16_t*)(ws + WS_YBR); bf16_t* Z = (bf16_t*)(ws + WS_Z); bf16_t* YA = (bf16_t*)(ws + WS_YA); bf16_t* MG = (bf16_t*)(ws + WS_MERGED);
    bf16_t* X1S = (bf16_t*)(ws + WS_X1S); bf16_t* UP = (bf16_t*)(ws + WS_UP); bf16_t* ACT = (bf16_t*)(ws + WS_ACT);
    float* YF = (float*)(ws + WS_H);

    (void)hipMemsetAsync(ws + WS_CTL, 0, CTL_ZERO_BYTES, stream);
    Args a{};
    for (int i = 0; i < 27; ++i) a.in[i] = (const float*)d_in[i];
    a.out = out; a.ws = ws;
#define RUN(lo_, hi_) do { a.ph_lo = (lo_); a.ph_hi = (hi_); hipLaunchKernelGGL(mega, dim3(grid), dim3(NTHREADS), LDS_BYTES, stream, a); } while (0)
#define OPT(p) ((OPT_MASK >> (p)) & 1)
#if MK_ONE_LAUNCH
    a.ph_lo = 0; a.ph_hi = PH_COUNT;
    void* kargs[] = {&a};
    hipError_t e = hipLaunchCooperativeKernel((const void*)mega, dim3(grid), dim3(NTHREADS), kargs, LDS_BYTES, stream);
    if (e != hipSuccess) fprintf(stderr, "kernel_launch: cooperative launch failed: %s\n", hipGetErrorString(e));
#else
    if (OPT(0)) RUN(PH_PRO, PH_PRO + 1); else k_mod<<<dim3(6 * D / 256, NB + 1), 256, 0, stream>>>(c, c_ctx, mod_w, mod_b, MOD);
    if (OPT(1)) RUN(PH_NORM1, PH_NORM1 + 1);
    else { k_norm1<<<(M + MC) / 4, 256, 0, stream>>>(x, ctx, n1g, MOD, H); k_biasup<<<dim3(F2 / 256, NB), 256, 0, stream>>>(MOD, w_up, BIASUP); }
    if (OPT(2)) RUN(PH_GEMM1, PH_GEMM1 + 1);
    else { k_gemm<EpiIn><<<dim3(PCOLS / 64, M / 64), 256, 0, stream>>>(H, D, w_in, PCOLS, D, EpiIn{AG, P});
           k_gemm<EpiInCtx><<<dim3(SW / 64, MC / 64), 256, 0, stream>>>(H + (size_t)M * D, D, w_in, PCOLS, D, EpiInCtx{AG}); }
    if (OPT(3)) { RUN(PH_SSME, PH_SSME + 1); RUN(PH_SCAN, PH_SCAN + 1); RUN(PH_SSMY, PH_SSMY + 1); }
    else { k_ybr<<<(unsigned)(((size_t)M * SW + 255) / 256), 256, 0, stream>>>(P, sconv_w, YBR);
           k_ssm<<<dim3(NB, NG), 64, 0, stream>>>(AG, lam_re, lam_im, log_dt, b_re, b_im, c_re, c_im, ssm_d, YF, Z); }
    if (OPT(4)) RUN(PH_GLU, PH_GLU + 1); else k_gemm<EpiGluN><<<dim3(SW / 64, M / 64), 256, 0, stream>>>(Z, SW, glu_w, SW, SW, EpiGluN{Z, glu_b, YA});
    if (OPT(5)) RUN(PH_PROJ, PH_PROJ + 1);
    else { k_gemm<EpiProjAN><<<dim3(D / 64, M / 64), 256, 0, stream>>>(YA, SW, proj_a, D, SW, EpiProjAN{P, MG});
           k_gemm<EpiProjBN><<<dim3(D / 64, M / 64), 256, 0, stream>>>(YBR, SW, proj_b, D, SW, EpiProjBN{P, MG}); }
    if (OPT(6)) RUN(PH_OUT, PH_OUT + 1);
    else { k_gemm<EpiOutN><<<dim3(D / 64, M / 64), 256, 0, stream>>>(MG, D, w_out, D, D, EpiOutN{x, MOD, n2g, out, X1S}); k_rowss<<<M / 4, 256, 0, stream>>>(out, SS1); }
    if (OPT(7)) { RUN(PH_UP0, PH_UP0 + 1); RUN(PH_CONV0, PH_CONV0 + 1); RUN(PH_DOWN0UP1, PH_DOWN0UP1 + 1); RUN(PH_CONV1, PH_CONV1 + 1); RUN(PH_DOWN1, PH_DOWN1 + 1); RUN(PH_FINAL, PH_FINAL + 1); }
    else {
        for (int half = 0; half < 2; ++half) { const int row0 = half * HALF_ROWS;
            k_gemm<EpiUpN><<<dim3(F2 / 64, HALF_ROWS / 64), 256, 0, stream>>>(X1S + (size_t)row0 * D, D, w_up, F2, D, EpiUpN{SS1, BIASUP, UP, row0, 0});
            k_conv<<<(unsigned)(((size_t)HALF_ROWS * FH + 255) / 256), 256, 0, stream>>>(UP, conv_w, ACT);
            k_gemm<EpiDownN><<<dim3(D / 64, HALF_ROWS / 64), 256, 0, stream>>>(ACT, FH, w_down, D, FH, EpiDownN{MOD, out, row0, 0}); }
        k_final<<<M / 4, 256, 0, stream>>>(out, final_g);
    }
#endif
}
```

Before: 3.848 ms.

## Rewrite conv phase with LDS-staged async loads and batch memory-bound phases

Replaces the depthwise 3x3 conv macro with a per-wave routine that streams rows into a five-slot LDS ring via global_load_lds, using a zero buffer for halo padding. The gated short-conv pass now pulls work chunks from an atomic counter and prefetches several rows per iteration. The norm1 and final-norm loops process multiple rows at once, the scan preloads its E values into registers, and the gemv tasks are split finer with batched weight loads. A PROBE_DUP switch for repeating phases is also added, off by default. The intent is more memory-level parallelism in the bandwidth-bound phases, at the cost of more registers and LDS use and a dependence on the counter and zero buffer being cleared.

Measured after the change: 3.356 ms. 1.15x faster.

```diff
diff --git a/kernel.hip b/kernel.hip
--- a/kernel.hip
+++ b/kernel.hip
@@ -6,6 +6,9 @@
 
 #ifndef MK_ONE_LAUNCH
 #define MK_ONE_LAUNCH 1
+#endif
+#ifndef PROBE_DUP
+#define PROBE_DUP 0x0
 #endif
 #ifndef OPT_MASK
 #define OPT_MASK 0xFF
@@ -35,6 +38,8 @@
 
 constexpr size_t MiB = 1ull << 20;
 constexpr size_t WS_CTL = 0;
+constexpr size_t WS_ZEROS = 32 * 1024;
+constexpr size_t WS_YBRCNT = 33 * 1024;
 constexpr size_t WS_MOD = 64 * 1024;
 constexpr size_t WS_BIASUP = 1 * MiB;
 constexpr size_t WS_SS1 = 2 * MiB;
@@ -277,11 +282,11 @@
 struct Unit { const char* A; const char* B; int pm, pn, z; };
 
 struct PlainSched {
-    const char* A; const char* B; size_t a_tile, b_tile; int nM, nN, nwg, G, c, z;
+    const char* A; const char* B; size_t a_tile, b_tile; int nM, nN, nwg, G, c, z, reps = 1;
     __device__ void init(const void* A_, int lda, const void* B_, int ldb, int Mr, int N, int G_, int c_, int z_) {
         A = (const char*)A_; B = (const char*)B_; a_tile = (size_t)BM * lda * 2; b_tile = (size_t)BM * ldb * 2; nM = Mr / BM; nN = N / BM; nwg = nM * nN; G = G_; c = c_; z = z_; }
     __device__ bool next(int i, Unit& u) const {
-        const long L = (long)i * G + c; if (L >= nwg) return false;
+        long L = (long)i * G + c; if (L >= (long)nwg * reps) return false; L %= nwg;
         int wgid = (int)L; { const int q = nwg / NXCD, r = nwg % NXCD, xcd = wgid % NXCD, off = wgid / NXCD; wgid = (xcd < r ? xcd * (q + 1) : r * (q + 1) + (xcd - r) * q) + off; }
         const int nig = WGM * nN, gid = wgid / nig, fm = gid * WGM, gsz = (nM - fm) < WGM ? (nM - fm) : WGM;
         u.pm = fm + ((wgid % nig) % gsz); u.pn = (wgid % nig) / gsz; u.z = z;
@@ -546,7 +551,7 @@
 
 __device__ __forceinline__ void transpose_item(const float* W, int K, int N, bf16_t* WT, LAS float* scr, int item, int lane) {
     const int nblk = N / 32, kb = item / nblk, nb = item % nblk, k0 = 64 * kb, n0 = 32 * nb;
-#pragma unroll 8
+#pragma unroll
     for (int i = 0; i < 32; ++i) { const int kk = 2 * i + (lane >> 5); scr[kk * 33 + (lane & 31)] = W[(size_t)(k0 + kk) * N + n0 + (lane & 31)]; }
     LDS_WAIT(); asm volatile("" ::: "memory");
     const int c = lane & 7;
@@ -566,10 +571,14 @@
 #pragma unroll
         for (int r = 0; r < R; ++r) { float v = rp(r)[k0 + ks + lane]; if (SILU) v = v * fsig(v); scr[lane * 36 + r] = v; }
         LDS_WAIT(); asm volatile("" ::: "memory");
-#pragma unroll 4
-        for (int kk = 0; kk < 64; ++kk) { const float w = W[(size_t)(k0 + ks + kk) * ldw + n];
-#pragma unroll
-            for (int r = 0; r < R; ++r) acc[r] += scr[kk * 36 + r] * w; }
+#pragma unroll 1
+        for (int kh = 0; kh < 64; kh += 32) { float w[32];
+#pragma unroll
+            for (int kk = 0; kk < 32; ++kk) w[kk] = W[(size_t)(k0 + ks + kh + kk) * ldw + n];
+#pragma unroll
+            for (int kk = 0; kk < 32; ++kk) {
+#pragma unroll
+                for (int r = 0; r < R; ++r) acc[r] += scr[(kh + kk) * 36 + r] * w[kk]; } }
         LDS_WAIT(); asm volatile("" ::: "memory");
     }
     const float bz = (bias && k0 == 0) ? bias[n] : 0.f;
@@ -578,6 +587,54 @@
 }
 struct ModRows { const float* c; const float* c_ctx; __device__ __forceinline__ const float* operator()(int r) const { return r < NB ? c + (size_t)r * D : c_ctx; } };
 struct Sh2Rows { const float* MOD; __device__ __forceinline__ const float* operator()(int r) const { return MOD + (size_t)r * 6 * D + 3 * D; } };
+
+
+__device__ __forceinline__ void conv_phase(LAS unsigned char* wl, const bf16_t* UP, const float* conv_w, bf16_t* ACT, const unsigned char* zeros, int gw, int NGW, int lane) {
+    constexpr int SLOT = 3072, NSLOT = 5, NTASK = (HALF_ROWS / SEQ) * 88 * 4;
+    const int q = lane & 7, t0 = lane >> 3;
+    const unsigned char* upb = (const unsigned char*)UP;
+    for (int task = gw; task < NTASK; task += NGW) {
+        const int strip = task & 3, slab = (task >> 2) % 88, b = task / 352, c0 = strip * 16, ch0 = slab * 32;
+        f32x4 wa[9], wv[9];
+#pragma unroll
+        for (int k = 0; k < 9; ++k) { wa[k] = *(const f32x4*)(conv_w + k * F2 + ch0 + q * 4); wv[k] = *(const f32x4*)(conv_w + k * F2 + FH + ch0 + q * 4); }
+        unsigned off[3]; bool ok[3]; unsigned zoff[3];
+#pragma unroll
+        for (int i = 0; i < 3; ++i) { const int e = i * 64 + lane, part = e / 72, tk = (e % 72) >> 2, pc = e & 3, col = c0 - 1 + tk;
+            ok[i] = (e < 144) && col >= 0 && col < 64; zoff[i] = (unsigned)pc * 16u;
+            off[i] = (unsigned)((((size_t)b * SEQ + col) * F2 + (size_t)part * FH + ch0) * 2 + pc * 16); }
+#define CONV_ISSUE(s_) do { const int s__ = (s_); const int r__ = s__ - 1; const bool rok = (r__ >= 0) && (r__ < 32); const int sl__ = s__ % NSLOT; \
+        _Pragma("unroll") for (int i = 0; i < 3; ++i) { const unsigned char* src = (rok && ok[i]) ? upb + off[i] + (size_t)r__ * (64 * F2 * 2) : zeros + zoff[i]; \
+            __builtin_amdgcn_global_load_lds((const unsigned*)src, (LAS unsigned*)(wl + sl__ * SLOT + i * 1024), 16, 0, 0); } } while (0)
+        asm volatile("s_waitcnt lgkmcnt(0)" ::: "memory");
+#pragma unroll 1
+        for (int s0 = 0; s0 < 5; ++s0) CONV_ISSUE(s0);
+#pragma unroll 1
+        for (int r = 0; r < 32; ++r) {
+            if (r < 30) asm volatile("s_waitcnt vmcnt(6)" ::: "memory"); else if (r == 30) asm volatile("s_waitcnt vmcnt(3)" ::: "memory"); else asm volatile("s_waitcnt vmcnt(0)" ::: "memory");
+            const int sb0 = (r % NSLOT) * SLOT, sb1 = ((r + 1) % NSLOT) * SLOT, sb2 = ((r + 2) % NSLOT) * SLOT;
+#pragma unroll
+            for (int tt = 0; tt < 2; ++tt) { const int tk = t0 + 8 * tt;
+                f32x4 sa = {0.f, 0.f, 0.f, 0.f}, sv = {0.f, 0.f, 0.f, 0.f};
+#pragma unroll
+                for (int ky = 0; ky < 3; ++ky) { const int sb = ky == 0 ? sb0 : (ky == 1 ? sb1 : sb2);
+#pragma unroll
+                    for (int kx = 0; kx < 3; ++kx) { const LAS unsigned char* p = wl + sb + (tk + kx) * 64 + q * 8;
+                        const u32x2 ua = *(const LAS u32x2*)p, uv = *(const LAS u32x2*)(p + 1152);
+                        const f32x4 fa = {__uint_as_float(ua.x << 16), __uint_as_float(ua.x & 0xffff0000u), __uint_as_float(ua.y << 16), __uint_as_float(ua.y & 0xffff0000u)};
+                        const f32x4 fv = {__uint_as_float(uv.x << 16), __uint_as_float(uv.x & 0xffff0000u), __uint_as_float(uv.y << 16), __uint_as_float(uv.y & 0xffff0000u)};
+                        sa += wa[ky * 3 + kx] * fa; sv += wv[ky * 3 + kx] * fv; } }
+                f32x4 o;
+#pragma unroll
+                for (int e = 0; e < 4; ++e) o[e] = sa[e] * fsig(sa[e]) * sv[e];
+                u32x2 w; w.x = cvt_pk_bf16(o[0], o[1]); w.y = cvt_pk_bf16(o[2], o[3]);
+                *(u32x2*)(ACT + ((size_t)b * SEQ + r * 64 + c0 + tk) * FH + ch0 + q * 4) = w; }
+            asm volatile("s_waitcnt lgkmcnt(0)" ::: "memory");
+            if (r + 5 < 34) CONV_ISSUE(r + 5);
+        }
+#undef CONV_ISSUE
+    }
+}
 
 __global__ void __launch_bounds__(NTHREADS, 2) mega(Args a) {
     extern __shared__ __attribute__((aligned(16))) unsigned char lds_raw[];
@@ -608,9 +665,11 @@
 
     const int lo = a.ph_lo, hi = a.ph_hi;
 #define IN(k) (lo <= (k) && (k) < hi)
+#define REPS(k) (((PROBE_DUP >> (k)) & 1) ? 2 : 1)
 #define SEAM(k) do { if (IN(k) && IN((k) + 1)) grid.sync(); } while (0)
 
-    if (IN(PH_PRO)) {
+    if (IN(PH_PRO)) for (int rep = 0; rep < REPS(PH_PRO); ++rep) {
+        if (rep) __syncthreads();
         for (int i = gt; i < NG * 2 * 65 * PS; i += NGT) {
             const int p = i & 63, e = (i >> 6) % 65, gd = i / (65 * 64), dir = gd & 1, g = gd >> 1;
             const float dt = expf(log_dt[dir * NG + g]); float pr, pi;
@@ -653,15 +712,15 @@
                 transpose_item(w_down, FH, D, WDOWN, wscr, r, lane);
             }
         }
-        {
+        if (rep == 0) {
             const ModRows rp{cvec, c_ctx};
-            for (int task = NGW - 1 - gw; task < (6 * D / 64) * 4; task += NGW) { const int cb = task >> 2, ks = task & 3;
-                gemv_task<NB + 1, true>(wscr, rp, mod_w, 6 * D, cb * 64, ks * 256, 256, MOD, 6 * D, mod_b, lane); }
+            for (int task = NGW - 1 - gw; task < (6 * D / 64) * 16; task += NGW) { const int cb = task >> 4, ks = task & 15;
+                gemv_task<NB + 1, true>(wscr, rp, mod_w, 6 * D, cb * 64, ks * 64, 64, MOD, 6 * D, mod_b, lane); }
         }
     }
     SEAM(PH_PRO);
 
-    if (IN(PH_NORM1)) {
+    if (IN(PH_NORM1)) for (int rep = 0; rep < REPS(PH_NORM1); ++rep) {
         for (int task = gw; task < NG * 256; task += NGW) {
             const int g = task >> 8, n = task & 255, dir = n >> 7, ri = (n >> 6) & 1, p = n & 63;
             const int j = lane, e = dir ? j : 63 - j;
@@ -700,30 +759,42 @@
                 u32x4 o; o.x = cvt_pk_bf16(v[0], v[1]); o.y = cvt_pk_bf16(v[2], v[3]); o.z = cvt_pk_bf16(v[4], v[5]); o.w = cvt_pk_bf16(v[6], v[7]);
                 *(u32x4*)(dst + 1024 + kk0) = o; }
         }
-        {
+        if (rep == 0) {
             const Sh2Rows rp{MOD};
-            for (int task = NGW - 1 - gw; task < (F2 / 64) * 4; task += NGW) { const int cb = task >> 2, ks = task & 3;
-                gemv_task<NB, false>(wscr, rp, w_up, F2, cb * 64, ks * 256, 256, BIASUP, F2, nullptr, lane); }
-        }
-        for (int row = gw; row < M + MC; row += NGW) {
-            const float* xr; int mr;
-            if (row < M) { xr = x + (size_t)row * D; mr = row >> 11; } else { xr = ctx + (size_t)(row - M) * D; mr = NB; }
-            const float* sh = MOD + (size_t)mr * 6 * D; const float* sc = sh + D;
-            f32x4 v[4]; float ss = 0.f;
-#pragma unroll
-            for (int jq = 0; jq < 4; ++jq) { v[jq] = *(const f32x4*)(xr + 4 * lane + 256 * jq); ss += (v[jq][0] * v[jq][0] + v[jq][1] * v[jq][1]) + (v[jq][2] * v[jq][2] + v[jq][3] * v[jq][3]); }
-            ss = wave_sum(ss); const float r = rsqrtf(ss * (1.f / D) + EPS);
-#pragma unroll
-            for (int jq = 0; jq < 4; ++jq) { const int col = 4 * lane + 256 * jq;
-                const f32x4 o = v[jq] * r * *(const f32x4*)(n1g + col) * (*(const f32x4*)(sc + col) + 1.f) + *(const f32x4*)(sh + col);
-                u32x2 w; w.x = cvt_pk_bf16(o[0], o[1]); w.y = cvt_pk_bf16(o[2], o[3]); *(u32x2*)(H + (size_t)row * D + col) = w; }
+            for (int task = NGW - 1 - gw; task < (F2 / 64) * 16; task += NGW) { const int cb = task >> 4, ks = task & 15;
+                gemv_task<NB, false>(wscr, rp, w_up, F2, cb * 64, ks * 64, 64, BIASUP, F2, nullptr, lane); }
+        }
+        for (int row0 = gw; row0 < M + MC; row0 += 4 * NGW) {
+            f32x4 v[4][4]; float ss[4];
+#pragma unroll
+            for (int u = 0; u < 4; ++u) { const int row = row0 + u * NGW; ss[u] = 0.f;
+                if (row < M + MC) { const float* xr = row < M ? x + (size_t)row * D : ctx + (size_t)(row - M) * D;
+#pragma unroll
+                    for (int jq = 0; jq < 4; ++jq) v[u][jq] = *(const f32x4*)(xr + 4 * lane + 256 * jq); } }
+#pragma unroll
+            for (int u = 0; u < 4; ++u) { const int row = row0 + u * NGW;
+                if (row < M + MC) {
+#pragma unroll
+                    for (int jq = 0; jq < 4; ++jq) ss[u] += (v[u][jq][0] * v[u][jq][0] + v[u][jq][1] * v[u][jq][1]) + (v[u][jq][2] * v[u][jq][2] + v[u][jq][3] * v[u][jq][3]); } }
+#pragma unroll
+            for (int o = 1; o < 64; o <<= 1) {
+#pragma unroll
+                for (int u = 0; u < 4; ++u) ss[u] += __shfl_xor(ss[u], o); }
+#pragma unroll
+            for (int u = 0; u < 4; ++u) { const int row = row0 + u * NGW;
+                if (row < M + MC) { const int mr = row < M ? (row >> 11) : NB; const float* sh = MOD + (size_t)mr * 6 * D; const float* sc = sh + D;
+                    const float r = rsqrtf(ss[u] * (1.f / D) + EPS);
+#pragma unroll
+                    for (int jq = 0; jq < 4; ++jq) { const int col = 4 * lane + 256 * jq;
+                        const f32x4 o = v[u][jq] * r * *(const f32x4*)(n1g + col) * (*(const f32x4*)(sc + col) + 1.f) + *(const f32x4*)(sh + col);
+                        u32x2 w; w.x = cvt_pk_bf16(o[0], o[1]); w.y = cvt_pk_bf16(o[2], o[3]); *(u32x2*)(H + (size_t)row * D + col) = w; } } }
         }
     }
     SEAM(PH_NORM1);
 
     if (IN(PH_GEMM1)) {
         const EpiGemm1 Ep{AG, P};
-        { pg8::PlainSched S; S.init(H, D, WIN, D, M, PCOLS, G, bx, 0); pg8::gemm_phase(lds, D, D, D, S, Ep); }
+        { pg8::PlainSched S; S.init(H, D, WIN, D, M, PCOLS, G, bx, 0); S.reps = REPS(PH_GEMM1); pg8::gemm_phase(lds, D, D, D, S, Ep); }
         { pg8::PlainSched S; S.init(H + (size_t)M * D, D, WIN, D, MC, SW, G, bx, 1); pg8::gemm_phase(lds, D, D, D, S, Ep); }
     }
     SEAM(PH_GEMM1);
@@ -731,36 +802,55 @@
     if (IN(PH_SSME)) {
         { pg8::BatchSched S; S.init(AG, AGK, (size_t)AGR * AGK * 2, WE, 1024, (size_t)256 * 1024 * 2, 5, 1, NG, G, bx); pg8::gemm_phase(lds, 1024, AGK, 1024, S, EpiE{E}); }
         {
-            const int q = gt & 63; f32x4 w[3][2];
+            const int q = tid & 63, rl = tid >> 6; f32x4 w[3][2];
 #pragma unroll
             for (int k = 0; k < 3; ++k) { w[k][0] = *(const f32x4*)(sconv_w + k * SW + q * 8); w[k][1] = *(const f32x4*)(sconv_w + k * SW + q * 8 + 4); }
-            for (int m = gt >> 6; m < M; m += NGT >> 6) {
-                const int t = m & 2047; f32x4 s0 = {0.f, 0.f, 0.f, 0.f}, s1 = {0.f, 0.f, 0.f, 0.f};
-#pragma unroll
-                for (int k = 0; k < 3; ++k) { const int tt = t + k - 1; if (tt < 0 || tt >= SEQ) continue; const bf16_t* pr = P + (size_t)(m + k - 1) * PW + q * 8;
-                    f32x4 c0, c1, x0, x1; unpack8(*(const u32x4*)(pr + 512), c0, c1); unpack8(*(const u32x4*)(pr + 1024), x0, x1);
-                    s0 += w[k][0] * (c0 * x0); s1 += w[k][1] * (c1 * x1); }
-                f32x4 g0, g1; unpack8(*(const u32x4*)(P + (size_t)m * PW + q * 8), g0, g1);
-                *(u32x4*)(YBR + (size_t)m * SW + q * 8) = pack8(g0 * s0, g1 * s1);
+            volatile LAS int* s_chunk = (volatile LAS int*)(lds + 131072 + 64);
+            unsigned* cnt = (unsigned*)(ws + WS_YBRCNT);
+            for (;;) {
+                __syncthreads();
+                if (tid == 0) *s_chunk = (int)__hip_atomic_fetch_add(cnt, 1u, __ATOMIC_RELAXED, __HIP_MEMORY_SCOPE_AGENT);
+                __syncthreads();
+                const int chunk = *s_chunk; if (chunk >= M / 128) break;
+#pragma unroll 1
+                for (int it = 0; it < 16; it += 2) {
+                    u32x4 cw[2][3], xw[2][3], gwd[2];
+#pragma unroll
+                    for (int u = 0; u < 2; ++u) { const int m = chunk * 128 + (it + u) * 8 + rl, t = m & 2047;
+#pragma unroll
+                        for (int k = 0; k < 3; ++k) { const int tt = t + k - 1; const bool okk = tt >= 0 && tt < SEQ; const bf16_t* pr = P + (size_t)(okk ? m + k - 1 : m) * PW + q * 8;
+                            cw[u][k] = *(const u32x4*)(pr + 512); xw[u][k] = *(const u32x4*)(pr + 1024); if (!okk) { cw[u][k] = (u32x4){0u, 0u, 0u, 0u}; xw[u][k] = (u32x4){0u, 0u, 0u, 0u}; } }
+                        gwd[u] = *(const u32x4*)(P + (size_t)m * PW + q * 8); }
+#pragma unroll
+                    for (int u = 0; u < 2; ++u) { const int m = chunk * 128 + (it + u) * 8 + rl; f32x4 s0 = {0.f, 0.f, 0.f, 0.f}, s1 = {0.f, 0.f, 0.f, 0.f};
+#pragma unroll
+                        for (int k = 0; k < 3; ++k) { f32x4 c0, c1, x0, x1; unpack8(cw[u][k], c0, c1); unpack8(xw[u][k], x0, x1); s0 += w[k][0] * (c0 * x0); s1 += w[k][1] * (c1 * x1); }
+                        f32x4 g0, g1; unpack8(gwd[u], g0, g1);
+                        *(u32x4*)(YBR + (size_t)m * SW + q * 8) = pack8(g0 * s0, g1 * s1); }
+                }
             }
         }
     }
     SEAM(PH_SSME);
 
-    if (IN(PH_SCAN)) {
+    if (IN(PH_SCAN)) for (int rep = 0; rep < REPS(PH_SCAN); ++rep) {
         for (int idx = gt; idx < NB * NG * 2 * PS; idx += NGT) {
             const int p = idx & 63, dir = (idx >> 6) & 1, g = (idx >> 7) & 31, b = idx >> 12;
             const f32x2 aT = APW[(((size_t)g * 2 + dir) * 65 + 64) * 64 + p];
             const float* Eg = E + (size_t)g * AGR * 256 + dir * 128 + p;
             bf16_t* Sg = AG + (size_t)g * AGR * AGK + 1024 + dir * 128 + p;
+            float er[NCC + NCL], ei[NCC + NCL];
+#pragma unroll
+            for (int cc = 0; cc < NCC; ++cc) { const int c = dir ? NCC - 1 - cc : cc; const int row = NB * NCL + b * NCC + c; er[cc] = Eg[(size_t)row * 256]; ei[cc] = Eg[(size_t)row * 256 + 64]; }
+#pragma unroll
+            for (int cc = 0; cc < NCL; ++cc) { const int c = dir ? NCL - 1 - cc : cc; const int row = b * NCL + c; er[NCC + cc] = Eg[(size_t)row * 256]; ei[NCC + cc] = Eg[(size_t)row * 256 + 64]; }
             float sr = 0.f, si = 0.f;
-            for (int cc = 0; cc < NCC; ++cc) { const int c = dir ? NCC - 1 - cc : cc; const int row = NB * NCL + b * NCC + c;
-                const float er = Eg[(size_t)row * 256], ei = Eg[(size_t)row * 256 + 64];
-                const float nr = aT.x * sr - aT.y * si + er, ni = aT.x * si + aT.y * sr + ei; sr = nr; si = ni; }
+#pragma unroll
+            for (int cc = 0; cc < NCC; ++cc) { const float nr = aT.x * sr - aT.y * si + er[cc], ni = aT.x * si + aT.y * sr + ei[cc]; sr = nr; si = ni; }
+#pragma unroll
             for (int cc = 0; cc < NCL; ++cc) { const int c = dir ? NCL - 1 - cc : cc; const int row = b * NCL + c;
                 Sg[(size_t)row * AGK] = f2bf(sr); Sg[(size_t)row * AGK + 64] = f2bf(si);
-                const float er = Eg[(size_t)row * 256], ei = Eg[(size_t)row * 256 + 64];
-                const float nr = aT.x * sr - aT.y * si + er, ni = aT.x * si + aT.y * sr + ei; sr = nr; si = ni; }
+                const float nr = aT.x * sr - aT.y * si + er[NCC + cc], ni = aT.x * si + aT.y * sr + ei[NCC + cc]; sr = nr; si = ni; }
         }
     }
     SEAM(PH_SCAN);
@@ -782,51 +872,29 @@
     if (IN(PH_OUT)) { pg8::PlainSched S; S.init(MG, D, WOUT, D, M, D, G, bx, 0); pg8::gemm_phase(lds, D, D, D, S, EpiOut{x, MOD, n2g, out, X1S, SS1}); }
     SEAM(PH_OUT);
 
-#define CONV_PHASE() do { \
-        for (int item = bx; item < (HALF_ROWS / SEQ) * 11 * 8; item += G) { \
-            const int cgp = item & 7, chg = (item >> 3) % 11, b = item / 88; \
-            const int chunk = chg * 64 + lane, c = cgp * 8 + wave, ch = chunk * 4; \
-            f32x4 wa[9], wv[9]; \
-            _Pragma("unroll") for (int k = 0; k < 9; ++k) { wa[k] = *(const f32x4*)(conv_w + k * F2 + ch); wv[k] = *(const f32x4*)(conv_w + k * F2 + FH + ch); } \
-            const bf16_t* base = UP + ((size_t)b * SEQ + c) * F2 + ch; \
-            f32x4 A[3][3], V[3][3]; \
-            _Pragma("unroll") for (int rr = 0; rr < 3; ++rr) _Pragma("unroll") for (int kx = 0; kx < 3; ++kx) { A[rr][kx] = (f32x4){0.f, 0.f, 0.f, 0.f}; V[rr][kx] = (f32x4){0.f, 0.f, 0.f, 0.f}; } \
-            _Pragma("unroll") for (int kx = 0; kx < 3; ++kx) { const int cc = c + kx - 1; if (cc >= 0 && cc < 64) { const bf16_t* s = base + (ptrdiff_t)(kx - 1) * F2; \
-                const u32x2 ua = *(const u32x2*)s, uv = *(const u32x2*)(s + FH); \
-                A[2][kx] = (f32x4){__uint_as_float(ua.x << 16), __uint_as_float(ua.x & 0xffff0000u), __uint_as_float(ua.y << 16), __uint_as_float(ua.y & 0xffff0000u)}; \
-                V[2][kx] = (f32x4){__uint_as_float(uv.x << 16), __uint_as_float(uv.x & 0xffff0000u), __uint_as_float(uv.y << 16), __uint_as_float(uv.y & 0xffff0000u)}; } } \
-            for (int r = 0; r < 32; ++r) { \
-                _Pragma("unroll") for (int kx = 0; kx < 3; ++kx) { A[0][kx] = A[1][kx]; A[1][kx] = A[2][kx]; V[0][kx] = V[1][kx]; V[1][kx] = V[2][kx]; A[2][kx] = (f32x4){0.f, 0.f, 0.f, 0.f}; V[2][kx] = (f32x4){0.f, 0.f, 0.f, 0.f}; } \
-                if (r < 31) { _Pragma("unroll") for (int kx = 0; kx < 3; ++kx) { const int cc = c + kx - 1; if (cc >= 0 && cc < 64) { const bf16_t* s = base + ((ptrdiff_t)(r + 1) * 64 + (kx - 1)) * F2; \
-                    const u32x2 ua = *(const u32x2*)s, uv = *(const u32x2*)(s + FH); \
-                    A[2][kx] = (f32x4){__uint_as_float(ua.x << 16), __uint_as_float(ua.x & 0xffff0000u), __uint_as_float(ua.y << 16), __uint_as_float(ua.y & 0xffff0000u)}; \
-                    V[2][kx] = (f32x4){__uint_as_float(uv.x << 16), __uint_as_float(uv.x & 0xffff0000u), __uint_as_float(uv.y << 16), __uint_as_float(uv.y & 0xffff0000u)}; } } } \
-                f32x4 sa = {0.f, 0.f, 0.f, 0.f}, sv = {0.f, 0.f, 0.f, 0.f}; \
-                _Pragma("unroll") for (int ky = 0; ky < 3; ++ky) _Pragma("unroll") for (int kx = 0; kx < 3; ++kx) { sa += wa[ky * 3 + kx] * A[ky][kx]; sv += wv[ky * 3 + kx] * V[ky][kx]; } \
-                f32x4 o; _Pragma("unroll") for (int e = 0; e < 4; ++e) o[e] = sa[e] * fsig(sa[e]) * sv[e]; \
-                u32x2 w; w.x = cvt_pk_bf16(o[0], o[1]); w.y = cvt_pk_bf16(o[2], o[3]); \
-                *(u32x2*)(ACT + ((size_t)b * SEQ + r * 64 + c) * FH + ch) = w; \
-            } \
-        } } while (0)
-
-    if (IN(PH_UP0)) { pg8::PlainSched S; S.init(X1S, D, WUP, D, HALF_ROWS, F2, G, bx, 0); pg8::gemm_phase(lds, D, D, D, S, EpiUp{SS1, BIASUP, UP, 0}); }
+    if (IN(PH_UP0)) { pg8::PlainSched S; S.init(X1S, D, WUP, D, HALF_ROWS, F2, G, bx, 0); S.reps = REPS(PH_UP0); pg8::gemm_phase(lds, D, D, D, S, EpiUp{SS1, BIASUP, UP, 0}); }
     SEAM(PH_UP0);
-    if (IN(PH_CONV0)) CONV_PHASE();
+    if (IN(PH_CONV0)) for (int rep = 0; rep < REPS(PH_CONV0); ++rep) conv_phase(lds + wave * 16384, UP, conv_w, ACT, ws + WS_ZEROS, gw, NGW, lane);
     SEAM(PH_CONV0);
     if (IN(PH_DOWN0UP1)) {
         { pg8::PlainSched S; S.init(ACT, FH, WDOWN, FH, HALF_ROWS, D, G, bx, 0); pg8::gemm_phase(lds, FH, FH, FH, S, EpiDown{MOD, out, SS2, 0}); }
         { pg8::PlainSched S; S.init(X1S + (size_t)HALF_ROWS * D, D, WUP, D, HALF_ROWS, F2, G, bx, 0); pg8::gemm_phase(lds, D, D, D, S, EpiUp{SS1, BIASUP, UP, HALF_ROWS}); }
     }
     SEAM(PH_DOWN0UP1);
-    if (IN(PH_CONV1)) CONV_PHASE();
+    if (IN(PH_CONV1)) for (int rep = 0; rep < REPS(PH_CONV1); ++rep) conv_phase(lds + wave * 16384, UP, conv_w, ACT, ws + WS_ZEROS, gw, NGW, lane);
     SEAM(PH_CONV1);
     if (IN(PH_DOWN1)) { pg8::PlainSched S; S.init(ACT, FH, WDOWN, FH, HALF_ROWS, D, G, bx, 0); pg8::gemm_phase(lds, FH, FH, FH, S, EpiDown{MOD, out, SS2, HALF_ROWS}); }
     SEAM(PH_DOWN1);
 
     if (IN(PH_FINAL)) {
-        const int cq = gt & 255; const f32x4 fg = *(const f32x4*)(final_g + cq * 4);
-        for (int row = gt >> 8; row < M; row += NGT >> 8) {
-            const float rs = rsqrtf(SS2[row] * (1.f / D) + EPS); f32x4* p4 = (f32x4*)(out + (size_t)row * D + cq * 4); *p4 = *p4 * rs * fg; }
+        const int cq = gt & 255; const f32x4 fg = *(const f32x4*)(final_g + cq * 4); const int rstride = NGT >> 8;
+        for (int row = gt >> 8; row < M; row += 8 * rstride) {
+            f32x4 v[8]; float rs[8];
+#pragma unroll
+            for (int u = 0; u < 8; ++u) { const int rr = row + u * rstride; if (rr < M) { v[u] = *(const f32x4*)(out + (size_t)rr * D + cq * 4); rs[u] = SS2[rr]; } }
+#pragma unroll
+            for (int u = 0; u < 8; ++u) { const int rr = row + u * rstride; if (rr < M) *(f32x4*)(out + (size_t)rr * D + cq * 4) = v[u] * rsqrtf(rs[u] * (1.f / D) + EPS) * fg; }
+        }
     }
 }
 
```
